# Kernel optimization log

Hardware: AMD Instinct MI355X
Metric: run time of the kernel (lower is better)

## Reference

```python
"""One inference step (prompt group + sample group) of a YOCO-style hybrid decoder trunk.

Layer pattern (DEPTH layers): the first N_A_LAYERS layers are [pre-RMSNorm -> chunked causal gMLP
spatial-gating mixer (A)] + [pre-RMSNorm -> squared-ReLU MLP]; the remaining N_B_LAYERS layers are
[pre-RMSNorm -> native sparse attention mixer (B)] + [pre-RMSNorm -> squared-ReLU MLP]. All branch K/V of
mixer B (compressed-branch rows, selection-branch rows, window-branch rows) are projected ONCE from the
residual stream after the last A layer (including its MLP) and shared by every B layer.

Inputs:
  x_prompt     (BATCH, SEQ, D_MODEL)                    positions 0..SEQ-1
  x_sample     (DEC_BATCH, DEC_SEQ, D_MODEL)            positions PAST_LEN..PAST_LEN+DEC_SEQ-1
  cache_kv     (N_POOL, PAGE_SIZE, 4, N_KV, HEAD_DIM)   paged shared rows [k_cmp, v_cmp, k_slc, v_slc]
  state_kv_win (DEC_BATCH, min(WINDOW, PAST_LEN), 2, N_KV, HEAD_DIM)  last window rows [k_win, v_win]
  page_table   (DEC_BATCH, PAST_LEN // PAGE_SIZE) int32 logical -> physical page
  weights (see setup_inputs)
Returns (y_prompt, y_sample, kv_prompt, win_prompt, kv_sample, win_sample, v_a_sample):
  y_prompt   (BATCH, SEQ, D_MODEL)
  y_sample   (DEC_BATCH, DEC_SEQ, D_MODEL)
  kv_prompt  (BATCH, SEQ, 4, N_KV, HEAD_DIM)             new paged-cache rows written by the prompt
  win_prompt (BATCH, min(WINDOW, SEQ), 2, N_KV, HEAD_DIM) window buffer left by the prompt
  kv_sample  (DEC_BATCH, DEC_SEQ, 4, N_KV, HEAD_DIM)     new paged-cache rows of the sample tokens
  win_sample (DEC_BATCH, min(WINDOW, PAST_LEN), 2, N_KV, HEAD_DIM) updated window buffer
  v_a_sample (N_A_LAYERS, DEC_BATCH, DEC_SEQ, D_A)       normalised gMLP v rows of the newly opened chunk
"""
import jax
import jax.numpy as jnp
from jax import lax

D_MODEL = 2048
BATCH = 2
SEQ = 4096
DEPTH = 2
DEC_BATCH = 32
DEC_SEQ = 1
PAST_LEN = 8192
PAGE_SIZE = 128

N_A_LAYERS = DEPTH // 2
N_B_LAYERS = DEPTH - N_A_LAYERS
CHUNK = 128
D_A = D_MODEL
A_GROUPS = 16
A_GROUP_DIM = D_A // A_GROUPS
HEAD_DIM = 128
N_HEADS = D_MODEL // HEAD_DIM
N_KV = 2
Q_PER_KV = N_HEADS // N_KV
CMP_STRIDE = 16
CMP_BLOCK = 2 * CMP_STRIDE
SLC_BLOCK = 64
N_SELECT = 16
WINDOW = 512
N_BRANCH = 3
KV_ALIGN = 64
ROT_DIM = HEAD_DIM // 4
ROPE_THETA = 500000.0
Q_BLOCK = 128
D_FF = 4 * D_MODEL
EPS = 1e-6
NEG = -1e30
FORCE_BONUS = 1e4


def rms_norm(x, g):
    xf = x.astype(jnp.float32)
    y = xf * lax.rsqrt(jnp.mean(xf * xf, axis=-1, keepdims=True) + EPS)
    return (y * g.astype(jnp.float32)).astype(x.dtype)


def rope(x, pos):
    inv = ROPE_THETA ** (-jnp.arange(0, ROT_DIM, 2, dtype=jnp.float32) / ROT_DIM)
    ang = pos.astype(jnp.float32)[:, None] * inv[None, :]
    cos = jnp.cos(ang)[None, :, None, :]
    sin = jnp.sin(ang)[None, :, None, :]
    xr = x[..., :ROT_DIM].astype(jnp.float32)
    x1, x2 = xr[..., :ROT_DIM // 2], xr[..., ROT_DIM // 2:]
    rot = jnp.concatenate([x1 * cos - x2 * sin, x2 * cos + x1 * sin], axis=-1).astype(x.dtype)
    return jnp.concatenate([rot, x[..., ROT_DIM:]], axis=-1)


def sqrelu_mlp(x, g, w_up, w_down):
    h = rms_norm(x, g) @ w_up
    return x + jnp.square(jax.nn.relu(h)) @ w_down


def chunk_gmlp(x, g, w_in, v_g, w_s, b_s, w_out):
    B, T, _ = x.shape
    z = jax.nn.gelu(rms_norm(x, g) @ w_in)
    u, v = z[..., :D_A], z[..., D_A:]
    v = rms_norm(v, v_g)
    pad = (-T) % CHUNK
    nc = (T + pad) // CHUNK
    vc = jnp.pad(v, ((0, 0), (0, pad), (0, 0))).reshape(B, nc, CHUNK, A_GROUPS, A_GROUP_DIM)
    causal = jnp.tril(jnp.ones((CHUNK, CHUNK), dtype=bool))
    ws = jnp.where(causal[None], w_s, 0.0)
    mixed = jnp.einsum('gts,bcsgd->bctgd', ws, vc) + b_s.T[None, None, :, :, None]
    mixed = mixed.reshape(B, nc * CHUNK, D_A)[:, :T]
    return x + (u * mixed) @ w_out, v


def shared_kv_rows(h, pos, kv_g, w_kv, k_norm):
    B, T, _ = h.shape
    kv = (rms_norm(h, kv_g) @ w_kv).reshape(B, T, 6, N_KV, HEAD_DIM)
    k_slc = rope(rms_norm(kv[:, :, 2], k_norm[1]), pos)
    k_win = rope(rms_norm(kv[:, :, 4], k_norm[2]), pos)
    paged = jnp.stack([kv[:, :, 0], kv[:, :, 1], k_slc, kv[:, :, 3]], axis=2)
    win = jnp.stack([k_win, kv[:, :, 5]], axis=2)
    return paged, win


def compress(rows, pe, w1, w2):
    B, Tk = rows.shape[:2]
    sub = rows.reshape(B, Tk // CMP_STRIDE, CMP_STRIDE, N_KV, HEAD_DIM)
    first = jnp.einsum('bnrgd,rde->bnge', sub, w1[:CMP_STRIDE])
    second = jnp.einsum('bnrgd,rde->bnge', sub, w1[CMP_STRIDE:])
    bias = jnp.einsum('rd,rde->e', pe, w1)
    h = jax.nn.silu(first[:, :-1] + second[:, 1:] + bias)
    return h @ w2


def nsa_keys(rows, cmp_pe, cmp_w1, cmp_w2, k_norm):
    B, Tp = rows.shape[:2]
    kc = compress(rows[:, :, 0], cmp_pe[0], cmp_w1[0], cmp_w2[0])
    vc = compress(rows[:, :, 1], cmp_pe[1], cmp_w1[1], cmp_w2[1])
    n_cmp = kc.shape[1]
    cmp_pos = jnp.arange(n_cmp) * CMP_STRIDE + CMP_BLOCK - 1
    kc = rope(rms_norm(kc, k_norm[0]), cmp_pos)
    n_slc = Tp // SLC_BLOCK
    kb = rows[:, :, 2].reshape(B, n_slc, SLC_BLOCK, N_KV, HEAD_DIM).transpose(0, 3, 1, 2, 4)
    vb = rows[:, :, 3].reshape(B, n_slc, SLC_BLOCK, N_KV, HEAD_DIM).transpose(0, 3, 1, 2, 4)
    ci = jnp.arange(n_cmp)[:, None] * CMP_STRIDE
    sj = jnp.arange(n_slc)[None, :] * SLC_BLOCK
    overlap = ((ci < sj + SLC_BLOCK) & (ci + CMP_BLOCK > sj)).astype(jnp.float32)
    return kc, vc, cmp_pos, kb, vb, overlap


def nsa_queries(h, pos, g, w_in, q_g):
    B, T, _ = h.shape
    z = rms_norm(h, g) @ w_in
    q = z[..., :N_HEADS * HEAD_DIM].reshape(B, T, N_HEADS, HEAD_DIM)
    q = rope(rms_norm(q, q_g), pos)
    gates = jax.nn.sigmoid(z[..., N_HEADS * HEAD_DIM:].astype(jnp.float32)).astype(h.dtype)
    return q, gates.reshape(B, T, N_HEADS, N_BRANCH)


def nsa_attend(q, qpos, gates, kc, vc, cmp_pos, kb, vb, overlap, kw, vw, kw_pos):
    B, Tq = q.shape[:2]
    scale = HEAD_DIM ** -0.5
    qg = q.reshape(B, Tq, N_KV, Q_PER_KV, HEAD_DIM)
    t = qpos[:, None]
    s_c = jnp.einsum('bqgrd,bngd->bqgrn', qg, kc).astype(jnp.float32) * scale
    m_c = (cmp_pos[None, :] <= t)[None, :, None, None, :]
    p_c = jnp.where(m_c, jax.nn.softmax(jnp.where(m_c, s_c, NEG), axis=-1), 0.0)
    o_c = jnp.einsum('bqgrn,bngd->bqgrd', p_c.astype(vc.dtype), vc)
    imp = jnp.einsum('bqgn,ns->bqgs', p_c.sum(axis=3), overlap)
    n_slc = kb.shape[2]
    blk = jnp.arange(n_slc)[None, :]
    cur = t // SLC_BLOCK
    causal = (blk * SLC_BLOCK <= t)[None, :, None, :]
    forced = ((blk == 0) | (blk == cur) | (blk == cur - 1))[None, :, None, :]
    score = jnp.where(causal, imp + jnp.where(forced, FORCE_BONUS, 0.0), NEG)
    k_sel = min(N_SELECT, n_slc)
    vals, idx = lax.top_k(score, k_sel)
    sel_ok = vals > 0.5 * NEG
    idx_t = idx.transpose(0, 2, 1, 3).reshape(B, N_KV, Tq * k_sel)
    bi = jnp.arange(B)[:, None, None]
    gi = jnp.arange(N_KV)[None, :, None]
    ks = kb[bi, gi, idx_t].reshape(B, N_KV, Tq, k_sel, SLC_BLOCK, HEAD_DIM)
    vs = vb[bi, gi, idx_t].reshape(B, N_KV, Tq, k_sel, SLC_BLOCK, HEAD_DIM)
    s_s = jnp.einsum('bqgrd,bgqkld->bqgrkl', qg, ks).astype(jnp.float32) * scale
    tok = idx[..., None] * SLC_BLOCK + jnp.arange(SLC_BLOCK)
    m_s = sel_ok[..., None] & (tok <= qpos[None, :, None, None, None])
    s_s = jnp.where(m_s[:, :, :, None], s_s, NEG).reshape(B, Tq, N_KV, Q_PER_KV, k_sel * SLC_BLOCK)
    p_s = jax.nn.softmax(s_s, axis=-1).reshape(B, Tq, N_KV, Q_PER_KV, k_sel, SLC_BLOCK)
    o_s = jnp.einsum('bqgrkl,bgqkld->bqgrd', p_s.astype(vs.dtype), vs)
    s_w = jnp.einsum('bqgrd,bkgd->bqgrk', qg, kw).astype(jnp.float32) * scale
    dist = t - kw_pos[None, :]
    m_w = ((dist >= 0) & (dist < WINDOW) & (kw_pos[None, :] >= 0))[None, :, None, None, :]
    p_w = jax.nn.softmax(jnp.where(m_w, s_w, NEG), axis=-1)
    o_w = jnp.einsum('bqgrk,bkgd->bqgrd', p_w.astype(vw.dtype), vw)
    g = gates.reshape(B, Tq, N_KV, Q_PER_KV, N_BRANCH)
    out = g[..., 0:1] * o_c + g[..., 1:2] * o_s + g[..., 2:3] * o_w
    return out.reshape(B, Tq, N_HEADS, HEAD_DIM)


def nsa_prompt(q, gates, keys, win):
    B, T = q.shape[:2]
    win_pad = jnp.pad(win, ((0, 0), (WINDOW, 0), (0, 0), (0, 0), (0, 0)))

    def one_block(qb):
        s = qb * Q_BLOCK
        qpos = s + jnp.arange(Q_BLOCK)
        q_b = lax.dynamic_slice_in_dim(q, s, Q_BLOCK, axis=1)
        g_b = lax.dynamic_slice_in_dim(gates, s, Q_BLOCK, axis=1)
        w_b = lax.dynamic_slice_in_dim(win_pad, s, Q_BLOCK + WINDOW, axis=1)
        kw_pos = s - WINDOW + jnp.arange(Q_BLOCK + WINDOW)
        return nsa_attend(q_b, qpos, g_b, *keys, w_b[:, :, 0], w_b[:, :, 1], kw_pos)

    out = lax.map(one_block, jnp.arange(T // Q_BLOCK))
    return out.transpose(1, 0, 2, 3, 4).reshape(B, T, N_HEADS, HEAD_DIM)


def setup_inputs(seed: int = 0) -> dict:
    key = jax.random.key(seed)
    ks = jax.random.split(key, 24)
    n_pages = PAST_LEN // PAGE_SIZE
    n_pool = (5 * DEC_BATCH * n_pages + 3) // 4
    win_keep = min(WINDOW, PAST_LEN)

    def nrm(k, shape, scale):
        return scale * jax.random.normal(k, shape, jnp.float32)

    def gain(k, shape):
        return 1.0 + 0.02 * jax.random.normal(k, shape, jnp.float32)

    page_table = jax.random.permutation(ks[4], n_pool)[:DEC_BATCH * n_pages]
    page_table = page_table.reshape(DEC_BATCH, n_pages).astype(jnp.int32)
    return {
        'x_prompt': nrm(ks[0], (BATCH, SEQ, D_MODEL), 1.0),
        'x_sample': nrm(ks[1], (DEC_BATCH, DEC_SEQ, D_MODEL), 1.0),
        'cache_kv': nrm(ks[2], (n_pool, PAGE_SIZE, 4, N_KV, HEAD_DIM), 1.0),
        'state_kv_win': nrm(ks[3], (DEC_BATCH, win_keep, 2, N_KV, HEAD_DIM), 1.0),
        'page_table': page_table,
        'a_norm': gain(ks[5], (N_A_LAYERS, D_MODEL)),
        'a_w_in': nrm(ks[6], (N_A_LAYERS, D_MODEL, 2 * D_A), D_MODEL ** -0.5),
        'a_v_norm': gain(ks[7], (N_A_LAYERS, D_A)),
        'a_w_s': nrm(ks[8], (N_A_LAYERS, A_GROUPS, CHUNK, CHUNK), CHUNK ** -0.5),
        'a_b_s': gain(ks[9], (N_A_LAYERS, A_GROUPS, CHUNK)),
        'a_w_out': nrm(ks[10], (N_A_LAYERS, D_A, D_MODEL), D_A ** -0.5),
        'mlp_norm': gain(ks[11], (DEPTH, D_MODEL)),
        'mlp_w_up': nrm(ks[12], (DEPTH, D_MODEL, D_FF), D_MODEL ** -0.5),
        'mlp_w_down': nrm(ks[13], (DEPTH, D_FF, D_MODEL), D_FF ** -0.5),
        'kv_norm': gain(ks[14], (D_MODEL,)),
        'w_kv': nrm(ks[15], (D_MODEL, 6 * N_KV * HEAD_DIM), D_MODEL ** -0.5),
        'cmp_pe': nrm(ks[16], (2, CMP_BLOCK, HEAD_DIM), 0.1),
        'cmp_w1': nrm(ks[17], (2, CMP_BLOCK, HEAD_DIM, HEAD_DIM), (CMP_BLOCK * HEAD_DIM) ** -0.5),
        'cmp_w2': nrm(ks[18], (2, HEAD_DIM, HEAD_DIM), HEAD_DIM ** -0.5),
        'k_norm': gain(ks[19], (3, HEAD_DIM)),
        'b_norm': gain(ks[20], (N_B_LAYERS, D_MODEL)),
        'b_w_in': nrm(ks[21], (N_B_LAYERS, D_MODEL, N_HEADS * HEAD_DIM + N_BRANCH * N_HEADS), D_MODEL ** -0.5),
        'b_q_norm': gain(ks[22], (N_B_LAYERS, HEAD_DIM)),
        'b_w_out': nrm(ks[23], (N_B_LAYERS, N_HEADS * HEAD_DIM, D_MODEL), (N_HEADS * HEAD_DIM) ** -0.5),
    }


def reference(x_prompt, x_sample, cache_kv, state_kv_win, page_table, a_norm, a_w_in, a_v_norm,
              a_w_s, a_b_s, a_w_out, mlp_norm, mlp_w_up, mlp_w_down, kv_norm, w_kv, cmp_pe,
              cmp_w1, cmp_w2, k_norm, b_norm, b_w_in, b_q_norm, b_w_out):
    bp, T = x_prompt.shape[:2]
    bd, td = x_sample.shape[:2]
    past_len = page_table.shape[1] * cache_kv.shape[1]
    win_keep_s = state_kv_win.shape[1]
    pos_p = jnp.arange(T)
    pos_s = past_len + jnp.arange(td)
    h_p, h_s = x_prompt, x_sample
    v_rows_s = []
    for layer in range(DEPTH):
        if layer < N_A_LAYERS:
            h_p, _ = chunk_gmlp(h_p, a_norm[layer], a_w_in[layer], a_v_norm[layer],
                                a_w_s[layer], a_b_s[layer], a_w_out[layer])
            h_s, v_s = chunk_gmlp(h_s, a_norm[layer], a_w_in[layer], a_v_norm[layer],
                                  a_w_s[layer], a_b_s[layer], a_w_out[layer])
            v_rows_s.append(v_s)
        else:
            if layer == N_A_LAYERS:
                kv_p, win_p = shared_kv_rows(h_p, pos_p, kv_norm, w_kv, k_norm)
                kv_s, win_s = shared_kv_rows(h_s, pos_s, kv_norm, w_kv, k_norm)
                pad_p = (-T) % KV_ALIGN
                rows_p = jnp.pad(kv_p, ((0, 0), (0, pad_p), (0, 0), (0, 0), (0, 0)))
                keys_p = nsa_keys(rows_p, cmp_pe, cmp_w1, cmp_w2, k_norm)
                past = cache_kv[page_table].reshape(bd, past_len, 4, N_KV, HEAD_DIM)
                pad_s = (-(past_len + td)) % KV_ALIGN
                rows_s = jnp.concatenate(
                    [past, kv_s, jnp.zeros((bd, pad_s, 4, N_KV, HEAD_DIM), past.dtype)], axis=1)
                keys_s = nsa_keys(rows_s, cmp_pe, cmp_w1, cmp_w2, k_norm)
                win_all_s = jnp.concatenate([state_kv_win, win_s], axis=1)
                kw_pos_s = past_len - win_keep_s + jnp.arange(win_keep_s + td)
            j = layer - N_A_LAYERS
            q, g = nsa_queries(h_p, pos_p, b_norm[j], b_w_in[j], b_q_norm[j])
            o = nsa_prompt(q, g, keys_p, win_p)
            h_p = h_p + o.reshape(bp, T, N_HEADS * HEAD_DIM) @ b_w_out[j]
            q, g = nsa_queries(h_s, pos_s, b_norm[j], b_w_in[j], b_q_norm[j])
            o = nsa_attend(q, pos_s, g, *keys_s, win_all_s[:, :, 0], win_all_s[:, :, 1], kw_pos_s)
            h_s = h_s + o.reshape(bd, td, N_HEADS * HEAD_DIM) @ b_w_out[j]
        h_p = sqrelu_mlp(h_p, mlp_norm[layer], mlp_w_up[layer], mlp_w_down[layer])
        h_s = sqrelu_mlp(h_s, mlp_norm[layer], mlp_w_up[layer], mlp_w_down[layer])
    win_new_p = win_p[:, T - min(WINDOW, T):]
    win_new_s = win_all_s[:, td:]
    v_a_s = jnp.stack(v_rows_s, axis=0)
    return (h_p, h_s, kv_p, win_new_p, kv_s, win_new_s, v_a_s)
```

## Files before the change

kernel.hip:

```cpp
#include <hip/hip_runtime.h>
#include <cstdio>
#include <cstdint>

#define GAS __attribute__((address_space(1)))
#define LAS __attribute__((address_space(3)))
typedef unsigned short bf16;
typedef short bf16x8 __attribute__((ext_vector_type(8)));
typedef float f32x4 __attribute__((ext_vector_type(4)));
typedef float f32x2 __attribute__((ext_vector_type(2)));
typedef float f32x16 __attribute__((ext_vector_type(16)));
typedef unsigned u32x4 __attribute__((ext_vector_type(4)));
typedef unsigned u32x2 __attribute__((ext_vector_type(2)));

constexpr int D = 2048, T = 4096, MP = 8192, MS = 32, DFF = 8192, NKVQ = 3840, HD = 128;
constexpr int PASTL = 8192, NPAGE = 64;
constexpr float EPS = 1e-6f;
constexpr size_t O_YP = 0, O_YS = 16777216, O_KVP = 16842752, O_WINP = 25231360, O_KVS = 25755648, O_WINS = 25788416, O_VAS = 34177024;
constexpr int LDS_BYTES = 147456;
constexpr int MISC_OFF = 139264;
constexpr int NT = 512;

__device__ __forceinline__ unsigned f2bf(float f) { unsigned u = __builtin_bit_cast(unsigned, f); return (u + 0x7fffu + ((u >> 16) & 1u)) >> 16; }
__device__ __forceinline__ unsigned pk2(float lo, float hi) { unsigned r; asm("v_cvt_pk_bf16_f32 %0, %1, %2" : "=v"(r) : "v"(lo), "v"(hi)); return r; }
__device__ __forceinline__ float readlane_f(float v, int l) { return __builtin_bit_cast(float, __builtin_amdgcn_readlane(__builtin_bit_cast(int, v), l)); }
__device__ __forceinline__ float bf2f(unsigned b) { return __builtin_bit_cast(float, b << 16); }
__device__ __forceinline__ float wave_sum(float v) {
#pragma unroll
    for (int o = 1; o < 64; o <<= 1) v += __shfl_xor(v, o);
    return v;
}
__device__ __forceinline__ float wave_max(float v) {
#pragma unroll
    for (int o = 1; o < 64; o <<= 1) v = fmaxf(v, __shfl_xor(v, o));
    return v;
}
__device__ __forceinline__ float gelu_t(float x) { const float y2 = (2.0f * 0.7978845608028654f * 1.4426950408889634f) * (x + 0.044715f * x * x * x); const float e = __builtin_amdgcn_exp2f(y2); return x - x * __builtin_amdgcn_rcpf(e + 1.f); }
__device__ __forceinline__ float silu_f(float x) { return x * __builtin_amdgcn_rcpf(1.f + __builtin_amdgcn_exp2f(-1.4426950408889634f * x)); }
__device__ __forceinline__ float sigmoid_f(float x) { return __builtin_amdgcn_rcpf(1.f + __builtin_amdgcn_exp2f(-1.4426950408889634f * x)); }
__device__ __forceinline__ int tid_opaque() { int t = threadIdx.x; asm volatile("" : "+v"(t)); return t; }
#define LDS_WAIT() asm volatile("s_waitcnt lgkmcnt(0)" ::: "memory")
#define VM_WAIT() asm volatile("s_waitcnt vmcnt(0)" ::: "memory")

#define XB_TMO      128
#define XB_XCNT(j)  (256  + 64 * (j))
#define XB_XSUB(j)  (1280 + 64 * (j))
#define XB_XGEN(j)  (2304 + 64 * (j))
#define XB_TOP      3328
#define XB_TOPGEN   3392
#define XCD_BAR_WORDS 3456
#define XB_SPIN_CAP (1u << 18)

__device__ __forceinline__ unsigned xb_ld(unsigned* p)              { return __hip_atomic_load(p, __ATOMIC_RELAXED, __HIP_MEMORY_SCOPE_AGENT); }
__device__ __forceinline__ unsigned xb_add(unsigned* p, unsigned v) { return __hip_atomic_fetch_add(p, v, __ATOMIC_RELAXED, __HIP_MEMORY_SCOPE_AGENT); }
__device__ __forceinline__ unsigned xb_xcc_id() { return (unsigned)__builtin_amdgcn_s_getreg((3 << 11) | 20) & 0xFu; }
#define XB_SPIN(cond, bar) do { unsigned _sp = 0; while (cond) { __builtin_amdgcn_s_sleep(1); \
    if ((++_sp & 255u) == 0u) { if (xb_ld(&(bar)[XB_TMO])) break; if (_sp > XB_SPIN_CAP) { atomicAdd(&(bar)[XB_TMO], 1u); break; } } } } while (0)

struct XcdBarrier {
    unsigned* bar; unsigned x;
    volatile LAS unsigned* st;
};

__device__ __forceinline__ XcdBarrier xcd_barrier_post(unsigned* bar, volatile LAS unsigned* st) {
    XcdBarrier b; b.bar = bar; b.x = xb_xcc_id(); b.st = st;
    if (threadIdx.x == 0) (void)xb_add(&bar[XB_XCNT(b.x)], 1u);
    return b;
}
__device__ __forceinline__ void xcd_barrier_complete(unsigned* bar, unsigned x, unsigned& nloc, unsigned& nx) {
    const unsigned G = gridDim.x * gridDim.y * gridDim.z;
    unsigned sum, cnt, mine, sp = 0u;
    for (;;) {
        sum = 0u; cnt = 0u; mine = 0u;
#pragma unroll
        for (unsigned j = 0; j < 16; ++j) { const unsigned c = xb_ld(&bar[XB_XCNT(j)]); sum += c; cnt += (c > 0u) ? 1u : 0u; mine = (j == x) ? c : mine; }
        if (sum == G) break;
        __builtin_amdgcn_s_sleep(1);
        if ((++sp & 255u) == 0u) { if (xb_ld(&bar[XB_TMO])) break; if (sp > XB_SPIN_CAP) { atomicAdd(&bar[XB_TMO], 1u); break; } }
    }
    nloc = mine > 0u ? mine : 1u; nx = cnt > 0u ? cnt : 1u;
}

__device__ __forceinline__ void xcd_barrier(const XcdBarrier& b) {
    asm volatile("s_waitcnt vmcnt(0)" ::: "memory");
    __syncthreads();
    if (threadIdx.x == 0) {
        unsigned* bar = b.bar;
        __builtin_amdgcn_s_waitcnt(0);
        unsigned nloc = b.st[0], nx = b.st[1];
        if (nloc == 0u) { xcd_barrier_complete(bar, b.x, nloc, nx); b.st[0] = nloc; b.st[1] = nx; }
        const unsigned old = xb_add(&bar[XB_XSUB(b.x)], 1u);
        const unsigned gen = old / nloc;
        if (old + 1u == (gen + 1u) * nloc) {
            __builtin_amdgcn_fence(__ATOMIC_RELEASE, "agent");
            asm volatile("s_waitcnt vmcnt(0)" ::: "memory");
            const unsigned og = xb_add(&bar[XB_TOP], 1u);
            const unsigned tg = og / nx;
            if (og + 1u == (tg + 1u) * nx) xb_add(&bar[XB_TOPGEN], 1u);
            else XB_SPIN(xb_ld(&bar[XB_TOPGEN]) == tg, bar);
            __builtin_amdgcn_fence(__ATOMIC_ACQUIRE, "agent");
            xb_add(&bar[XB_XGEN(b.x)], 1u);
            asm volatile("s_waitcnt vmcnt(0)" ::: "memory");
        } else {
            XB_SPIN(xb_ld(&bar[XB_XGEN(b.x)]) == gen, bar);
            __builtin_amdgcn_fence(__ATOMIC_ACQUIRE, "agent");
            asm volatile("s_waitcnt vmcnt(0)" ::: "memory");
        }
    }
    __syncthreads();
}

namespace pg8 {
#define PG8_LAS __attribute__((address_space(3)))
typedef unsigned short bf16_t;
constexpr int BM = 256, BK = 64, HALF = 128, HTB = HALF * BK * 2  , STAGE_BYTES = 8 * HTB, NXCD = 8, WGM = 8;

__host__ __device__ __forceinline__ int lds_byte(int r, int c) { const int st = (r >> 4) * 2 + (c >> 5), rr = r & 15, cc = c & 31, ob = rr * 64 + cc * 2; return st * 1024 + (ob ^ (((ob >> 9) & 1) << 5)); }
__host__ __device__ __forceinline__ void stage_rc(int b, int& R, int& C) { const int st = b / 1024, sb = b % 1024, swz = sb ^ (((sb >> 9) & 1) << 5); R = (st >> 1) * 16 + swz / 64; C = (st & 1) * 32 + (swz % 64) / 2; }
__host__ __device__ __forceinline__ int perm32(int rho) { const int n = rho >> 4, i = rho & 15; return 8 * (i >> 2) + 4 * n + (i & 3); }

struct Unit { int pm, pn; };
struct Gemm { const bf16_t* A; const bf16_t* Bt; int M, N, K, lda, ldb; };

struct StaticOrder {
    int nM, nN, nwg, G, c;
    __host__ __device__ void init(int M, int N, int G_, int c_) { nM = M / BM; nN = N / BM; nwg = nM * nN; G = G_; c = c_; }
    __host__ __device__ bool next(int i, Unit& u) const {
        const long L = (long)i * G + c; if (L >= nwg) return false;
        int wgid = (int)L; { const int q = nwg / NXCD, r = nwg % NXCD, xcd = wgid % NXCD, off = wgid / NXCD; wgid = (xcd < r ? xcd * (q + 1) : r * (q + 1) + (xcd - r) * q) + off; }
        const int nig = WGM * nN, gid = wgid / nig, fm = gid * WGM, gsz = (nM - fm) < WGM ? (nM - fm) : WGM;
        u.pm = fm + ((wgid % nig) % gsz); u.pn = (wgid % nig) / gsz; return true;
    }
    __device__ __forceinline__ void a_ready(const Unit&) const {}
    __device__ __forceinline__ void done(const Unit&) const {}
};
struct SplitOrder : StaticOrder {
    int nA, perB;
    __device__ __forceinline__ bool next(int i, Unit& u) const {
        long L; if (c >= nA) { if (i >= perB) return false; L = (long)(c - nA) + (long)(G - nA) * i; } else { if (i >= 1) return false; L = (long)perB * (G - nA) + c; }
        if (L >= nwg) return false;
        int wgid = (int)L; { const int q = nwg / NXCD, r = nwg % NXCD, xcd = wgid % NXCD, off = wgid / NXCD; wgid = (xcd < r ? xcd * (q + 1) : r * (q + 1) + (xcd - r) * q) + off; }
        const int nig = WGM * nN, gid = wgid / nig, fm = gid * WGM, gsz = (nM - fm) < WGM ? (nM - fm) : WGM;
        u.pm = fm + ((wgid % nig) % gsz); u.pn = (wgid % nig) / gsz; return true;
    }
};
struct DiagOrder {
    int nunits, per, G, c;
    __device__ __forceinline__ bool next(int i, Unit& u) const { const int L = i * G + c; if (L >= nunits) return false; u.pm = L; u.pn = L / per; return true; }
    __device__ __forceinline__ void a_ready(const Unit&) const {}
    __device__ __forceinline__ void done(const Unit&) const {}
};

template <class Epi, class Sched, bool ALIGN_EPI = false, bool SP2 = false>
__device__ __forceinline__ void gemm_phase(PG8_LAS unsigned char* lds, const Gemm g, const Sched& S, const Epi& E) {
    const int tid = tid_opaque(), wid = __builtin_amdgcn_readfirstlane(tid >> 6), lane = tid & 63, wr = wid >> 2, wc = wid & 3, fr = lane & 15, fq = lane >> 4;
    const int K = g.K, nt = K / BK;
    unsigned voffA[2], voffB[2];
#pragma unroll
    for (int i = 0; i < 2; ++i) { int R, C; stage_rc(tid * 16 + i * 8192, R, C); const int Rb = Epi::PERM ? ((R & ~31) + perm32(R & 31)) : R;
        voffA[i] = (unsigned)(R * g.lda + C) * 2u; voffB[i] = (unsigned)(Rb * g.ldb + C) * 2u; }
    const size_t kstep = (size_t)(BK * 2);
    const size_t hstepA = (size_t)HALF * g.lda * 2, hstepB = (size_t)HALF * g.ldb * 2;
    const size_t tstepA = 2 * hstepA, tstepB = 2 * hstepB;
    const unsigned ldsw = (unsigned)wid * 1024u;
    const int aoff = lds_byte(wr * 64 + fr, fq * 8), boff = lds_byte(wc * 32 + fr, fq * 8);
#define PG8_SA(b, h) (((b) * 2 + (h)) * HTB)
#define PG8_SB(b, h) ((4 + (b) * 2 + (h)) * HTB)
#define PG8_STAGE(bufoff, gbase, voff) do { _Pragma("unroll") for (int _i = 0; _i < 2; ++_i) \
        __builtin_amdgcn_global_load_lds((const unsigned*)((const char*)(gbase) + (voff)[_i]), (PG8_LAS unsigned*)(lds + (bufoff) + ldsw + _i * 8192), 16, 0, 0); } while (0)
#define PG8_LDA(dst, b, h) do { _Pragma("unroll") for (int m = 0; m < 4; ++m) _Pragma("unroll") for (int k = 0; k < 2; ++k) dst[m][k] = *(const PG8_LAS bf16x8*)(lds + PG8_SA(b, h) + aoff + m * 2048 + k * 1024); } while (0)
#define PG8_LDB(dst, b, h) do { _Pragma("unroll") for (int n = 0; n < 2; ++n) _Pragma("unroll") for (int k = 0; k < 2; ++k) dst[n][k] = *(const PG8_LAS bf16x8*)(lds + PG8_SB(b, h) + boff + n * 2048 + k * 1024); } while (0)
#define PG8_MMA(ai, bj, At, Bt) do { __builtin_amdgcn_s_setprio(1); _Pragma("unroll") for (int m = 0; m < 4; ++m) _Pragma("unroll") for (int n = 0; n < 2; ++n) _Pragma("unroll") for (int k = 0; k < 2; ++k) \
        acc[ai][bj][m][n] = __builtin_amdgcn_mfma_f32_16x16x32_bf16(Bt[n][k], At[m][k], acc[ai][bj][m][n], 0, 0, 0); __builtin_amdgcn_s_setprio(0); } while (0)
#define PG8_WAIT_V(n) asm volatile("s_waitcnt vmcnt(" #n ")" ::: "memory")
#define PG8_WAIT_L(n) asm volatile("s_waitcnt lgkmcnt(" #n ")" ::: "memory")
#define PG8_BAR __builtin_amdgcn_s_barrier()
#define PG8_SCHED __builtin_amdgcn_sched_barrier(0)
    Unit cur, nxt; int ui = 0;
    if (!S.next(0, cur)) return;
    f32x4 acc[2][2][4][2];
    E.init(acc, cur, wr, wc, fr, fq);
    bf16x8 At[4][2], B0[2][2], B1[2][2];
    const char* cA = (const char*)g.A + (size_t)cur.pm * tstepA; const char* cB = (const char*)g.Bt + (size_t)cur.pn * tstepB;
    S.a_ready(cur);
    if constexpr (SP2) {
        PG8_STAGE(PG8_SB(0, 0), cB, voffB); PG8_STAGE(PG8_SB(0, 1), cB + hstepB, voffB); PG8_STAGE(PG8_SA(0, 0), cA, voffA); PG8_STAGE(PG8_SA(0, 1), cA + hstepA, voffA);
        if (wr == 1) PG8_BAR;
        PG8_WAIT_V(2); PG8_BAR;
        PG8_STAGE(PG8_SB(1, 0), cB + kstep, voffB); PG8_STAGE(PG8_SA(1, 0), cA + kstep, voffA); PG8_STAGE(PG8_SB(1, 1), cB + hstepB + kstep, voffB);
        PG8_WAIT_V(6); PG8_BAR;
    } else {
        PG8_STAGE(PG8_SB(0, 0), cB, voffB); PG8_STAGE(PG8_SA(0, 0), cA, voffA); PG8_STAGE(PG8_SB(0, 1), cB + hstepB, voffB); PG8_STAGE(PG8_SA(0, 1), cA + hstepA, voffA);
        if (wr == 1) PG8_BAR;
        PG8_WAIT_V(4); PG8_BAR;
        PG8_STAGE(PG8_SB(1, 0), cB + kstep, voffB); PG8_STAGE(PG8_SA(1, 0), cA + kstep, voffA); PG8_STAGE(PG8_SB(1, 1), cB + hstepB + kstep, voffB);
        PG8_WAIT_V(6); PG8_BAR;
    }
    for (;;) {
        const bool has_next = S.next(ui + 1, nxt);
        const char* nA = has_next ? (const char*)g.A + (size_t)nxt.pm * tstepA : cA; const char* nB = has_next ? (const char*)g.Bt + (size_t)nxt.pn * tstepB : cB;
        for (int t = 0; t < nt; t += 2) {
            const bool last = (t == nt - 2);
            const char* a1 = cA + (size_t)(t + 1) * kstep;
            const char* a2 = last ? nA : cA + (size_t)(t + 2) * kstep; const char* b2 = last ? nB : cB + (size_t)(t + 2) * kstep;
            const char* a3 = a2 + kstep; const char* b3 = b2 + kstep;
            if (last && has_next) S.a_ready(nxt);
            if constexpr (SP2) {
            PG8_LDB(B0, 0, 0); PG8_LDB(B1, 0, 1); PG8_SCHED; PG8_LDA(At, 0, 0); PG8_STAGE(PG8_SA(1, 1), a1 + hstepA, voffA);
            PG8_WAIT_V(8); PG8_WAIT_L(0); PG8_BAR; PG8_MMA(0, 0, At, B0); PG8_MMA(0, 1, At, B1); PG8_BAR; PG8_SCHED;
            PG8_LDA(At, 0, 1); PG8_STAGE(PG8_SB(0, 0), b2, voffB); PG8_STAGE(PG8_SB(0, 1), b2 + hstepB, voffB); PG8_STAGE(PG8_SA(0, 0), a2, voffA);
            PG8_WAIT_V(8); PG8_WAIT_L(0); PG8_BAR; PG8_MMA(1, 0, At, B0); PG8_MMA(1, 1, At, B1); PG8_BAR; PG8_SCHED;
            PG8_LDB(B0, 1, 0); PG8_LDB(B1, 1, 1); PG8_SCHED; PG8_LDA(At, 1, 0); PG8_STAGE(PG8_SA(0, 1), a2 + hstepA, voffA);
            PG8_WAIT_V(8); PG8_WAIT_L(0); PG8_BAR; PG8_MMA(0, 0, At, B0); PG8_MMA(0, 1, At, B1); PG8_BAR; PG8_SCHED;
            PG8_LDA(At, 1, 1); PG8_STAGE(PG8_SB(1, 0), b3, voffB); PG8_STAGE(PG8_SB(1, 1), b3 + hstepB, voffB); PG8_STAGE(PG8_SA(1, 0), a3, voffA);
            PG8_WAIT_V(8); PG8_WAIT_L(0); PG8_BAR; PG8_MMA(1, 0, At, B0); PG8_MMA(1, 1, At, B1); PG8_BAR; PG8_SCHED;
            } else {
            PG8_LDB(B0, 0, 0); PG8_SCHED; PG8_LDA(At, 0, 0); PG8_STAGE(PG8_SA(1, 1), a1 + hstepA, voffA);
            PG8_WAIT_L(8); PG8_BAR; PG8_WAIT_L(0); PG8_MMA(0, 0, At, B0); PG8_BAR; PG8_SCHED;
            PG8_LDB(B1, 0, 1); PG8_STAGE(PG8_SB(0, 0), b2, voffB);
            PG8_BAR; PG8_WAIT_L(0); PG8_MMA(0, 1, At, B1); PG8_BAR;
            PG8_LDA(At, 0, 1); PG8_STAGE(PG8_SA(0, 0), a2, voffA);
            PG8_BAR; PG8_WAIT_L(0); PG8_MMA(1, 0, At, B0); PG8_BAR; PG8_SCHED;
            PG8_STAGE(PG8_SB(0, 1), b2 + hstepB, voffB);
            PG8_WAIT_V(6); PG8_BAR; PG8_MMA(1, 1, At, B1); PG8_BAR;
            PG8_LDB(B0, 1, 0); PG8_SCHED; PG8_LDA(At, 1, 0); PG8_STAGE(PG8_SA(0, 1), a2 + hstepA, voffA);
            PG8_WAIT_L(8); PG8_BAR; PG8_WAIT_L(0); PG8_MMA(0, 0, At, B0); PG8_BAR; PG8_SCHED;
            PG8_LDB(B1, 1, 1); PG8_STAGE(PG8_SB(1, 0), b3, voffB);
            PG8_BAR; PG8_WAIT_L(0); PG8_MMA(0, 1, At, B1); PG8_BAR;
            PG8_LDA(At, 1, 1); PG8_STAGE(PG8_SA(1, 0), a3, voffA);
            PG8_BAR; PG8_WAIT_L(0); PG8_MMA(1, 0, At, B0); PG8_BAR; PG8_SCHED;
            PG8_STAGE(PG8_SB(1, 1), b3 + hstepB, voffB);
            PG8_WAIT_V(6); PG8_BAR; PG8_MMA(1, 1, At, B1); PG8_BAR;
            }
        }
        if constexpr (ALIGN_EPI) { if (wr == 0) PG8_BAR; }
        E(acc, cur, wr, wc, fr, fq); S.done(cur);
        if (!has_next) break;
        E.init(acc, nxt, wr, wc, fr, fq);
        cur = nxt; cA = nA; cB = nB; ++ui;
        if constexpr (ALIGN_EPI) { if (wr == 1) PG8_BAR; }
    }
    PG8_WAIT_V(0);
    if constexpr (!ALIGN_EPI) { if (wr == 0) PG8_BAR; }
    PG8_BAR;
#undef PG8_SA
#undef PG8_SB
#undef PG8_STAGE
#undef PG8_LDA
#undef PG8_LDB
#undef PG8_MMA
#undef PG8_WAIT_V
#undef PG8_WAIT_L
#undef PG8_BAR
#undef PG8_SCHED
}
}

struct Params {
    const void* in[24]; float* out; unsigned char* ws;
    __device__ __forceinline__ const float* x_p() const { return (const float*)in[0]; }
    __device__ __forceinline__ const float* x_s() const { return (const float*)in[1]; }
    __device__ __forceinline__ const float* cache() const { return (const float*)in[2]; }
    __device__ __forceinline__ const float* state() const { return (const float*)in[3]; }
    __device__ __forceinline__ const int* ptab() const { return (const int*)in[4]; }
    __device__ __forceinline__ const float* a_norm() const { return (const float*)in[5]; }
    __device__ __forceinline__ const float* a_w_in() const { return (const float*)in[6]; }
    __device__ __forceinline__ const float* a_v_norm() const { return (const float*)in[7]; }
    __device__ __forceinline__ const float* a_w_s() const { return (const float*)in[8]; }
    __device__ __forceinline__ const float* a_b_s() const { return (const float*)in[9]; }
    __device__ __forceinline__ const float* a_w_out() const { return (const float*)in[10]; }
    __device__ __forceinline__ const float* mlp_norm() const { return (const float*)in[11]; }
    __device__ __forceinline__ const float* mlp_w_up() const { return (const float*)in[12]; }
    __device__ __forceinline__ const float* mlp_w_down() const { return (const float*)in[13]; }
    __device__ __forceinline__ const float* kv_norm() const { return (const float*)in[14]; }
    __device__ __forceinline__ const float* w_kv() const { return (const float*)in[15]; }
    __device__ __forceinline__ const float* cmp_pe() const { return (const float*)in[16]; }
    __device__ __forceinline__ const float* cmp_w1() const { return (const float*)in[17]; }
    __device__ __forceinline__ const float* cmp_w2() const { return (const float*)in[18]; }
    __device__ __forceinline__ const float* k_norm() const { return (const float*)in[19]; }
    __device__ __forceinline__ const float* b_norm() const { return (const float*)in[20]; }
    __device__ __forceinline__ const float* b_w_in() const { return (const float*)in[21]; }
    __device__ __forceinline__ const float* b_q_norm() const { return (const float*)in[22]; }
    __device__ __forceinline__ const float* b_w_out() const { return (const float*)in[23]; }
    __device__ __forceinline__ unsigned* bar() const { return (unsigned*)(ws + 0ull); }
    __device__ __forceinline__ bf16* W_ain() const { return (bf16*)(ws + 65536ull); }
    __device__ __forceinline__ bf16* W_aout() const { return (bf16*)(ws + 16842752ull); }
    __device__ __forceinline__ bf16* W_up0() const { return (bf16*)(ws + 25231360ull); }
    __device__ __forceinline__ bf16* W_up1() const { return (bf16*)(ws + 58785792ull); }
    __device__ __forceinline__ bf16* W_dn0() const { return (bf16*)(ws + 92340224ull); }
    __device__ __forceinline__ bf16* W_dn1() const { return (bf16*)(ws + 125894656ull); }
    __device__ __forceinline__ bf16* W_kvq() const { return (bf16*)(ws + 159449088ull); }
    __device__ __forceinline__ bf16* W_bout() const { return (bf16*)(ws + 175177728ull); }
    __device__ __forceinline__ bf16* W_cmp() const { return (bf16*)(ws + 183566336ull); }
    __device__ __forceinline__ bf16* XB() const { return (bf16*)(ws + 185663488ull); }
    __device__ __forceinline__ bf16* U() const { return (bf16*)(ws + 219217920ull); }
    __device__ __forceinline__ bf16* V() const { return (bf16*)(ws + 252772352ull); }
    __device__ __forceinline__ bf16* GT() const { return (bf16*)(ws + 286326784ull); }
    __device__ __forceinline__ bf16* H1B() const { return (bf16*)(ws + 319881216ull); }
    __device__ __forceinline__ bf16* ACT() const { return (bf16*)(ws + 353435648ull); }
    __device__ __forceinline__ bf16* H2B() const { return (bf16*)(ws + 487653376ull); }
    __device__ __forceinline__ bf16* QN() const { return (bf16*)(ws + 521207808ull); }
    __device__ __forceinline__ bf16* KSLC() const { return (bf16*)(ws + 554762240ull); }
    __device__ __forceinline__ bf16* KWIN() const { return (bf16*)(ws + 558956544ull); }
    __device__ __forceinline__ bf16* VSLCT() const { return (bf16*)(ws + 563150848ull); }
    __device__ __forceinline__ bf16* VWINT() const { return (bf16*)(ws + 567345152ull); }
    __device__ __forceinline__ bf16* KC() const { return (bf16*)(ws + 571539456ull); }
    __device__ __forceinline__ bf16* VCT() const { return (bf16*)(ws + 571801600ull); }
    __device__ __forceinline__ bf16* OB() const { return (bf16*)(ws + 572063744ull); }
    __device__ __forceinline__ bf16* H3B() const { return (bf16*)(ws + 605618176ull); }
    __device__ __forceinline__ bf16* ACMP() const { return (bf16*)(ws + 639172608ull); }
    __device__ __forceinline__ bf16* ACMPS() const { return (bf16*)(ws + 647561216ull); }
    __device__ __forceinline__ float* x_ssq() const { return (float*)(ws + 915996672ull); }
    __device__ __forceinline__ float* v_ssq() const { return (float*)(ws + 917045248ull); }
    __device__ __forceinline__ float* H1() const { return (float*)(ws + 918093824ull); }
    __device__ __forceinline__ float* h1_ssq() const { return (float*)(ws + 985202688ull); }
    __device__ __forceinline__ float* H2() const { return (float*)(ws + 986251264ull); }
    __device__ __forceinline__ float* h2_ssq() const { return (float*)(ws + 1053360128ull); }
    __device__ __forceinline__ float* WINF() const { return (float*)(ws + 1054408704ull); }
    __device__ __forceinline__ float* QRAW() const { return (float*)(ws + 1071185920ull); }
    __device__ __forceinline__ float* GATE() const { return (float*)(ws + 1138294784ull); }
    __device__ __forceinline__ float* H3() const { return (float*)(ws + 1146683392ull); }
    __device__ __forceinline__ float* h3_ssq() const { return (float*)(ws + 1213792256ull); }
    __device__ __forceinline__ float* FCMP() const { return (float*)(ws + 1214840832ull); }
    __device__ __forceinline__ float* FCMPS() const { return (float*)(ws + 1216937984ull); }
    __device__ __forceinline__ float* ROPE() const { return (float*)(ws + 1284046848ull); }
    __device__ __forceinline__ float* CBIAS() const { return (float*)(ws + 1285099520ull); }
    __device__ __forceinline__ bf16* XSB() const { return (bf16*)(ws + 1285132288ull); }
    __device__ __forceinline__ bf16* GTS() const { return (bf16*)(ws + 1285263360ull); }
    __device__ __forceinline__ bf16* H1SB() const { return (bf16*)(ws + 1285394432ull); }
    __device__ __forceinline__ bf16* ACTS() const { return (bf16*)(ws + 1285525504ull); }
    __device__ __forceinline__ bf16* H2SB() const { return (bf16*)(ws + 1286049792ull); }
    __device__ __forceinline__ bf16* OSB() const { return (bf16*)(ws + 1286180864ull); }
    __device__ __forceinline__ bf16* H3SB() const { return (bf16*)(ws + 1286311936ull); }
    __device__ __forceinline__ float* xs_ssq() const { return (float*)(ws + 1286443008ull); }
    __device__ __forceinline__ float* US() const { return (float*)(ws + 1286451200ull); }
    __device__ __forceinline__ float* VS() const { return (float*)(ws + 1286713344ull); }
    __device__ __forceinline__ float* H1S() const { return (float*)(ws + 1286975488ull); }
    __device__ __forceinline__ float* h1s_ssq() const { return (float*)(ws + 1287237632ull); }
    __device__ __forceinline__ float* H2S() const { return (float*)(ws + 1287245824ull); }
    __device__ __forceinline__ float* h2s_ssq() const { return (float*)(ws + 1287507968ull); }
    __device__ __forceinline__ float* KVQS() const { return (float*)(ws + 1287516160ull); }
    __device__ __forceinline__ float* QS() const { return (float*)(ws + 1288007680ull); }
    __device__ __forceinline__ float* GS() const { return (float*)(ws + 1288269824ull); }
    __device__ __forceinline__ float* KCS() const { return (float*)(ws + 1288278016ull); }
    __device__ __forceinline__ float* VCS() const { return (float*)(ws + 1305055232ull); }
    __device__ __forceinline__ float* H3S() const { return (float*)(ws + 1321832448ull); }
    __device__ __forceinline__ float* h3s_ssq() const { return (float*)(ws + 1322094592ull); }
    __device__ __forceinline__ float* OSFC() const { return (float*)(ws + 1322102784ull); }
    __device__ __forceinline__ float* OSFW() const { return (float*)(ws + 1322364928ull); }
    __device__ __forceinline__ int* SELG() const { return (int*)(ws + 1322627072ull); }
    __device__ __forceinline__ float* FCMP8() const { return (float*)(ws + 1322631168ull); }
    __device__ __forceinline__ float* CBIASF() const { return (float*)(ws + 1339408384ull); }
};
constexpr size_t WS_TOTAL = 1339412480ull;

__device__ __forceinline__ float row_rs(const float* part, int row, int fq) {
    const GAS f32x4* q = (const GAS f32x4*)(part + (size_t)row * 32 + fq * 8);
    const f32x4 a = q[0], b = q[1];
    float s = ((a.x + a.y) + (a.z + a.w)) + ((b.x + b.y) + (b.z + b.w));
    s += __shfl_xor(s, 16); s += __shfl_xor(s, 32);
    return rsqrtf(s * (1.0f / 2048.0f) + EPS);
}
struct EpiA1 {
    static constexpr bool PERM = true;
    bf16* U; bf16* V; const float* ssq_in; float* vssq;
    __device__ __forceinline__ void init(f32x4 (&acc)[2][2][4][2], const pg8::Unit&, int, int, int, int) const {
#pragma unroll
        for (int a = 0; a < 2; ++a)
#pragma unroll
            for (int b = 0; b < 2; ++b)
#pragma unroll
                for (int m = 0; m < 4; ++m)
#pragma unroll
                    for (int n = 0; n < 2; ++n) acc[a][b][m][n] = (f32x4){0.f, 0.f, 0.f, 0.f}; }
    __device__ __forceinline__ void operator()(const f32x4 (&acc)[2][2][4][2], const pg8::Unit& u, int wr, int wc, int fr, int fq) const {
        const int row0 = u.pm * 256 + wr * 64 + fr; const bool isv = u.pn >= 8;
        bf16* base = isv ? V : U; const int colt = (isv ? u.pn - 8 : u.pn) * 256 + wc * 32 + 8 * fq;
#pragma unroll
        for (int ai = 0; ai < 2; ++ai)
#pragma unroll
            for (int m = 0; m < 4; ++m) { const int row = row0 + ai * 128 + m * 16; const float rs = row_rs(ssq_in, row, fq); float q = 0.f;
                bf16* rowp = base + (size_t)row * 2048 + colt;
#pragma unroll
                for (int bj = 0; bj < 2; ++bj) { f32x4 v0 = acc[ai][bj][m][0] * rs, v1 = acc[ai][bj][m][1] * rs;
#pragma unroll
                    for (int j = 0; j < 4; ++j) { v0[j] = gelu_t(v0[j]); v1[j] = gelu_t(v1[j]); q += v0[j] * v0[j] + v1[j] * v1[j]; }
                    u32x4 w; w.x = pk2(v0[0], v0[1]); w.y = pk2(v0[2], v0[3]); w.z = pk2(v1[0], v1[1]); w.w = pk2(v1[2], v1[3]);
                    *(GAS u32x4*)(rowp + bj * 128) = w; }
                q += __shfl_xor(q, 16); q += __shfl_xor(q, 32);
                if (isv && fq == 0) vssq[(size_t)row * 32 + (u.pn - 8) * 4 + wc] = q; }
    }
};
struct EpiUp {
    static constexpr bool PERM = true;
    bf16* O; int ldc; const float* ssq_in;
    __device__ __forceinline__ void init(f32x4 (&acc)[2][2][4][2], const pg8::Unit&, int, int, int, int) const {
#pragma unroll
        for (int a = 0; a < 2; ++a)
#pragma unroll
            for (int b = 0; b < 2; ++b)
#pragma unroll
                for (int m = 0; m < 4; ++m)
#pragma unroll
                    for (int n = 0; n < 2; ++n) acc[a][b][m][n] = (f32x4){0.f, 0.f, 0.f, 0.f}; }
    __device__ __forceinline__ void operator()(const f32x4 (&acc)[2][2][4][2], const pg8::Unit& u, int wr, int wc, int fr, int fq) const {
        const int row0 = u.pm * 256 + wr * 64 + fr; const int colt = u.pn * 256 + wc * 32 + 8 * fq;
#pragma unroll
        for (int ai = 0; ai < 2; ++ai)
#pragma unroll
            for (int m = 0; m < 4; ++m) { const int row = row0 + ai * 128 + m * 16; const float rs = row_rs(ssq_in, row, fq);
                bf16* rowp = O + (size_t)row * ldc + colt;
#pragma unroll
                for (int bj = 0; bj < 2; ++bj) { f32x4 v0 = acc[ai][bj][m][0] * rs, v1 = acc[ai][bj][m][1] * rs;
#pragma unroll
                    for (int j = 0; j < 4; ++j) { const float a = fmaxf(v0[j], 0.f), b = fmaxf(v1[j], 0.f); v0[j] = a * a; v1[j] = b * b; }
                    u32x4 w; w.x = pk2(v0[0], v0[1]); w.y = pk2(v0[2], v0[3]); w.z = pk2(v1[0], v1[1]); w.w = pk2(v1[2], v1[3]);
                    *(GAS u32x4*)(rowp + bj * 128) = w; } }
    }
};
struct EpiRes {
    static constexpr bool PERM = false;
    const float* base; float* out; bf16* ob; float* ssq;
    __device__ __forceinline__ void init(f32x4 (&acc)[2][2][4][2], const pg8::Unit& u, int wr, int wc, int fr, int fq) const {
        const int row0 = u.pm * 256 + wr * 64 + fr, col0 = u.pn * 256 + wc * 32 + 4 * fq;
#pragma unroll
        for (int ai = 0; ai < 2; ++ai)
#pragma unroll
            for (int m = 0; m < 4; ++m) { const size_t off = (size_t)(row0 + ai * 128 + m * 16) * 2048 + col0;
#pragma unroll
                for (int bj = 0; bj < 2; ++bj)
#pragma unroll
                    for (int n = 0; n < 2; ++n) acc[ai][bj][m][n] = *(const GAS f32x4*)(base + off + bj * 128 + n * 16); } }
    __device__ __forceinline__ void operator()(const f32x4 (&acc)[2][2][4][2], const pg8::Unit& u, int wr, int wc, int fr, int fq) const {
        const int row0 = u.pm * 256 + wr * 64 + fr, col0 = u.pn * 256 + wc * 32 + 4 * fq;
#pragma unroll
        for (int ai = 0; ai < 2; ++ai)
#pragma unroll
            for (int m = 0; m < 4; ++m) { const int row = row0 + ai * 128 + m * 16; const size_t off = (size_t)row * 2048 + col0; float q = 0.f;
#pragma unroll
                for (int bj = 0; bj < 2; ++bj)
#pragma unroll
                    for (int n = 0; n < 2; ++n) { const f32x4 o = acc[ai][bj][m][n];
                        *(GAS f32x4*)(out + off + bj * 128 + n * 16) = o;
                        if (ob) { u32x2 w; w.x = pk2(o[0], o[1]); w.y = pk2(o[2], o[3]); *(GAS u32x2*)(ob + off + bj * 128 + n * 16) = w; }
                        q += (o[0] * o[0] + o[1] * o[1]) + (o[2] * o[2] + o[3] * o[3]); }
                q += __shfl_xor(q, 16); q += __shfl_xor(q, 32);
                if (ssq && fq == 0) ssq[(size_t)row * 32 + u.pn * 4 + wc] = q; }
    }
};
struct EpiKvq {
    static constexpr bool PERM = false;
    float *kvp, *winf, *qraw, *gate; const float* ssq_in; bf16* acmp;
    __device__ __forceinline__ void init(f32x4 (&acc)[2][2][4][2], const pg8::Unit&, int, int, int, int) const {
#pragma unroll
        for (int a = 0; a < 2; ++a)
#pragma unroll
            for (int b = 0; b < 2; ++b)
#pragma unroll
                for (int m = 0; m < 4; ++m)
#pragma unroll
                    for (int n = 0; n < 2; ++n) acc[a][b][m][n] = (f32x4){0.f, 0.f, 0.f, 0.f}; }
    __device__ __forceinline__ void operator()(const f32x4 (&acc)[2][2][4][2], const pg8::Unit& u, int wr, int wc, int fr, int fq) const {
        float* base; int ld, c0;
        if (u.pn < 4) { base = kvp; ld = 1024; c0 = u.pn * 256; } else if (u.pn < 6) { base = winf; ld = 512; c0 = (u.pn - 4) * 256; }
        else if (u.pn < 14) { base = qraw; ld = 2048; c0 = (u.pn - 6) * 256; } else { base = gate; ld = 256; c0 = 0; }
        const int row0 = u.pm * 256 + wr * 64 + fr, col0 = c0 + wc * 32 + 4 * fq;
#pragma unroll
        for (int ai = 0; ai < 2; ++ai)
#pragma unroll
            for (int m = 0; m < 4; ++m) { const int row = row0 + ai * 128 + m * 16; const float rs = row_rs(ssq_in, row, fq); float* rowp = base + (size_t)row * ld + col0;
#pragma unroll
                for (int bj = 0; bj < 2; ++bj)
#pragma unroll
                    for (int n = 0; n < 2; ++n) { const f32x4 v = acc[ai][bj][m][n] * rs; *(GAS f32x4*)(rowp + bj * 128 + n * 16) = v;
                        if (u.pn < 2) {
                            const int b = row >> 12, t = row & 4095; u32x2 w; w.x = pk2(v[0], v[1]); w.y = pk2(v[2], v[3]);
                            *(GAS u32x2*)(acmp + ((size_t)(u.pn * 1024 + (b * 2 + bj) * 256 + (t >> 4))) * 2048 + (t & 15) * 128 + wc * 32 + n * 16 + 4 * fq) = w; } } }
    }
};
struct EpiPlain {
    static constexpr bool PERM = false;
    float* C;
    __device__ __forceinline__ void init(f32x4 (&acc)[2][2][4][2], const pg8::Unit&, int, int, int, int) const {
#pragma unroll
        for (int a = 0; a < 2; ++a)
#pragma unroll
            for (int b = 0; b < 2; ++b)
#pragma unroll
                for (int m = 0; m < 4; ++m)
#pragma unroll
                    for (int n = 0; n < 2; ++n) acc[a][b][m][n] = (f32x4){0.f, 0.f, 0.f, 0.f}; }
    __device__ __forceinline__ void operator()(const f32x4 (&acc)[2][2][4][2], const pg8::Unit& u, int wr, int wc, int fr, int fq) const {
        const int row0 = u.pm * 256 + wr * 64 + fr, col0 = wc * 32 + 4 * fq;
#pragma unroll
        for (int ai = 0; ai < 2; ++ai)
#pragma unroll
            for (int m = 0; m < 4; ++m) { float* rowp = C + (size_t)(row0 + ai * 128 + m * 16) * 256 + col0;
#pragma unroll
                for (int bj = 0; bj < 2; ++bj)
#pragma unroll
                    for (int n = 0; n < 2; ++n) *(GAS f32x4*)(rowp + bj * 128 + n * 16) = acc[ai][bj][m][n]; }
    }
};

struct SkEpi { int mode; const float* ssq_in; float* f0; float* f1; const float* base; bf16* b0; float* ssq_out; };
__device__ __forceinline__ void skinny_gemm(LAS unsigned char* lds, const bf16* A, int K, const bf16* Bt, int N, const SkEpi e, int first = 0) {
    const int tid = tid_opaque(), wave = tid >> 6, lane = tid & 63, G = (int)gridDim.x - first, bx = (int)blockIdx.x - first;
    if (bx < 0 || bx >= N / 32) return;
    LAS float* red = (LAS float*)lds;
    LAS float* rst = (LAS float*)(lds + 8 * 32 * 33 * 4);
    if (e.ssq_in) { const int row = tid >> 4, sub = tid & 15; const GAS f32x4* q = (const GAS f32x4*)(e.ssq_in + row * 64 + sub * 4); const f32x4 a = q[0];
        float s = (a.x + a.y) + (a.z + a.w); s += __shfl_xor(s, 1); s += __shfl_xor(s, 2); s += __shfl_xor(s, 4); s += __shfl_xor(s, 8);
        if (sub == 0) rst[row] = rsqrtf(s * (1.0f / 2048.0f) + EPS); }
    else if (tid < 32) rst[tid] = 1.0f;
    __syncthreads();
    const int r = lane & 31, h = lane >> 5, kw = K / 8;
    for (int u = bx; u < N / 32; u += G) {
        const int n0 = u * 32;
        const GAS bf16* ap = (const GAS bf16*)A + (size_t)r * K + wave * kw + h * 32;
        const GAS bf16* bp = (const GAS bf16*)Bt + (size_t)(n0 + r) * K + wave * kw + h * 32;
        f32x16 acc;
#pragma unroll
        for (int i = 0; i < 16; ++i) acc[i] = 0.f;
        for (int k = 0; k < kw; k += 256) {
            bf16x8 a[16], b[16];
#pragma unroll
            for (int j = 0; j < 16; ++j) { a[j] = *(const GAS bf16x8*)(ap + k + 64 * (j >> 2) + 8 * (j & 3)); b[j] = *(const GAS bf16x8*)(bp + k + 64 * (j >> 2) + 8 * (j & 3)); }
#pragma unroll
            for (int j = 0; j < 16; ++j) acc = __builtin_amdgcn_mfma_f32_32x32x16_bf16(a[j], b[j], acc, 0, 0, 0);
        }
#pragma unroll
        for (int q = 0; q < 16; ++q) red[wave * (32 * 33) + ((q & 3) + 8 * (q >> 2) + 4 * h) * 33 + r] = acc[q];
        __syncthreads();
        const int j = tid & 31, i0 = tid >> 5;
#pragma unroll
        for (int ii = 0; ii < 2; ++ii) { const int i = i0 + 16 * ii; float v = 0.f;
#pragma unroll
            for (int w = 0; w < 8; ++w) v += red[w * (32 * 33) + i * 33 + j];
            const int col = n0 + j; const float rs = rst[i]; float o = 0.f;
            if (e.mode == 0) { e.f0[(size_t)i * N + col] = v * rs; }
            else if (e.mode == 1) { const float z = gelu_t(v * rs); if (col < 2048) e.f0[i * 2048 + col] = z; else e.f1[i * 2048 + col - 2048] = z; }
            else if (e.mode == 2) { o = e.base[(size_t)i * N + col] + v; e.f0[(size_t)i * N + col] = o; if (e.b0) e.b0[(size_t)i * N + col] = (bf16)f2bf(o); }
            else { const float a = fmaxf(v * rs, 0.f); e.b0[(size_t)i * N + col] = (bf16)f2bf(a * a); }
            if (e.mode == 2 && e.ssq_out) { float q = o * o; q += __shfl_xor(q, 1); q += __shfl_xor(q, 2); q += __shfl_xor(q, 4); q += __shfl_xor(q, 8); q += __shfl_xor(q, 16);
                if (j == 0) e.ssq_out[i * 64 + u] = q; } }
        __syncthreads();
    }
}

__device__ __forceinline__ void norm_rope2(float& a, float& b, const float* gain, const float* rope_row, int lane, bool do_rope) {
    const float ss = wave_sum(a * a + b * b); const float r = rsqrtf(ss * (1.0f / 128.0f) + EPS);
    a = a * r * gain[2 * lane]; b = b * r * gain[2 * lane + 1];
    if (do_rope) {
        const float pa = __shfl_xor(a, 8), pb = __shfl_xor(b, 8);
        if (lane < 16) { const int i = 2 * (lane & 7); const float c0 = rope_row[i], c1 = rope_row[i + 1], s0 = rope_row[16 + i], s1 = rope_row[16 + i + 1];
            if (lane < 8) { a = a * c0 - pa * s0; b = b * c1 - pb * s1; } else { a = a * c0 + pa * s0; b = b * c1 + pb * s1; } }
    }
}

__device__ __forceinline__ void transpose_item(const float* W, const float* gain, int K, int Nv, int ldw, bf16* WT, int row_off, int nblk, LAS float* scr, int item, int lane) {
    const int kb = item / nblk, nb = item % nblk, k0 = 64 * kb, n0 = 64 * nb; const int nn = n0 + 4 * (lane & 15), kq = lane >> 4;
    f32x4 v[16];
#pragma unroll
    for (int jx = 0; jx < 16; ++jx) { v[jx] = (f32x4){0.f, 0.f, 0.f, 0.f}; if (nn < Nv) v[jx] = __builtin_nontemporal_load((const GAS f32x4*)(W + (size_t)(k0 + 4 * jx + kq) * ldw + nn)); }
#pragma unroll
    for (int jx = 0; jx < 16; ++jx) { const int kk = 4 * jx + kq; const float gg = gain ? gain[k0 + kk] : 1.0f; LAS float* d = scr + kk * 65 + 4 * (lane & 15);
        d[0] = v[jx].x * gg; d[1] = v[jx].y * gg; d[2] = v[jx].z * gg; d[3] = v[jx].w * gg; }
    LDS_WAIT(); asm volatile("" ::: "memory");
#pragma unroll
    for (int jj = 0; jj < 8; ++jj) { const int id = lane + 64 * jj, n = id >> 3, ck = id & 7; const LAS float* s = scr + (8 * ck) * 65 + n;
        u32x4 o; o.x = pk2(s[0 * 65], s[1 * 65]); o.y = pk2(s[2 * 65], s[3 * 65]); o.z = pk2(s[4 * 65], s[5 * 65]); o.w = pk2(s[6 * 65], s[7 * 65]);
        *(GAS u32x4*)(WT + (size_t)(row_off + n0 + n) * K + k0 + 8 * ck) = o; }
    LDS_WAIT(); asm volatile("" ::: "memory");
}
__device__ __forceinline__ void row_to_bf16_ssq(const float* xrow, bf16* orow, float* slots, int nslots, int lane) {
    const GAS f32x4* xr = (const GAS f32x4*)xrow + lane; f32x4 v[8]; float s = 0.f;
#pragma unroll
    for (int j = 0; j < 8; ++j) { v[j] = xr[64 * j]; s += (v[j].x * v[j].x + v[j].y * v[j].y) + (v[j].z * v[j].z + v[j].w * v[j].w); }
    s = wave_sum(s);
    GAS unsigned long long* o8 = (GAS unsigned long long*)orow + lane;
#pragma unroll
    for (int j = 0; j < 8; ++j) o8[64 * j] = (unsigned long long)pk2(v[j].x, v[j].y) | ((unsigned long long)pk2(v[j].z, v[j].w) << 32);
    if (lane < nslots) slots[lane] = lane == 0 ? s : 0.f;
}
__device__ __forceinline__ void late_weights(const Params& p, LAS unsigned char* lds, int part, int wg, int nwg) {
    const int tid = tid_opaque(), wave = tid >> 6, lane = tid & 63; LAS float* scr = (LAS float*)(lds + wave * 16640);
    const int n = part == 0 ? 1024 + 4096 : 4096;
    for (int it = wg * 8 + wave; it < n; it += nwg * 8) { int r = it;
#define TR(W_, g_, WT_, K_, Nv_, ldw_, roff_, nblk_) { const int cnt = ((K_) / 64) * (nblk_); if (r < cnt) { transpose_item(W_, g_, K_, Nv_, ldw_, WT_, roff_, nblk_, scr, r, lane); continue; } r -= cnt; }
        if (part == 0) { TR(p.b_w_out(), nullptr, p.W_bout(), 2048, 2048, 2048, 0, 32)
                         TR(p.mlp_w_up() + (size_t)2048 * 8192, p.mlp_norm() + 2048, p.W_up1(), 2048, 8192, 8192, 0, 128) }
        else { TR(p.mlp_w_down() + (size_t)8192 * 2048, nullptr, p.W_dn1(), 8192, 2048, 2048, 0, 32) }
#undef TR
    }
}
__device__ __forceinline__ void cmp_stream_gemm(const Params& p, LAS unsigned char* lds) {
    const int tid = tid_opaque(), wave = tid >> 6, lane = tid & 63, c4 = lane >> 4, i = lane & 15, G = gridDim.x;
    unsigned sg[8], sl[8];
#pragma unroll
    for (int k = 0; k < 8; ++k) { const int id = tid + NT * k, n = id >> 4, q = id & 15; sg[k] = (unsigned)(n * 2048 + q * 8); sl[k] = (unsigned)(n * 256 + ((q ^ (n & 15)) * 16)); }
    for (int bp = blockIdx.x; bp < 512; bp += G) {
        const int cc = (bp >> 1) & 1, g = bp & 1, rem = bp >> 2, b = rem >> 2, q8 = rem & 3;
        const int n0 = (q8 * 8 + wave) * 16, pos0 = 16 * (n0 + i); const int page = p.ptab()[b * NPAGE + (pos0 >> 7)];
        const float* arow = p.cache() + ((size_t)page * 128 + (pos0 & 127)) * 1024 + cc * 256 + g * 128 + 8 * c4;
        const bf16* wsrc = p.W_cmp() + (size_t)cc * 256 * 2048;
        f32x4 acc[16];
#pragma unroll
        for (int nt = 0; nt < 16; ++nt) acc[nt] = (f32x4){0.f, 0.f, 0.f, 0.f};
        f32x4 ac[8], an[8]; u32x4 wb[8];
#define CS_BAR() do { asm volatile("s_waitcnt lgkmcnt(0)" ::: "memory"); __builtin_amdgcn_s_barrier(); asm volatile("" ::: "memory"); } while (0)
#pragma unroll
        for (int ks = 0; ks < 4; ++ks) { ac[2 * ks] = __builtin_nontemporal_load((const GAS f32x4*)(arow + 32 * ks)); ac[2 * ks + 1] = __builtin_nontemporal_load((const GAS f32x4*)(arow + 32 * ks + 4)); }
#pragma unroll
        for (int k = 0; k < 8; ++k) wb[k] = *(const GAS u32x4*)(wsrc + sg[k]);
#pragma unroll
        for (int k = 0; k < 8; ++k) *(LAS u32x4*)(lds + sl[k]) = wb[k];
        CS_BAR();
        for (int r = 0; r < 16; ++r) { const int buf = (r & 1) * 65536;
            if (r + 1 < 16) {
#pragma unroll
                for (int k = 0; k < 8; ++k) wb[k] = *(const GAS u32x4*)(wsrc + (r + 1) * 128 + sg[k]);
#pragma unroll
                for (int ks = 0; ks < 4; ++ks) { an[2 * ks] = __builtin_nontemporal_load((const GAS f32x4*)(arow + (size_t)(r + 1) * 1024 + 32 * ks)); an[2 * ks + 1] = __builtin_nontemporal_load((const GAS f32x4*)(arow + (size_t)(r + 1) * 1024 + 32 * ks + 4)); } }
#pragma unroll
            for (int ks = 0; ks < 4; ++ks) { u32x4 w; w.x = pk2(ac[2 * ks].x, ac[2 * ks].y); w.y = pk2(ac[2 * ks].z, ac[2 * ks].w); w.z = pk2(ac[2 * ks + 1].x, ac[2 * ks + 1].y); w.w = pk2(ac[2 * ks + 1].z, ac[2 * ks + 1].w);
                const bf16x8 af = __builtin_bit_cast(bf16x8, w);
#pragma unroll
                for (int nt = 0; nt < 16; ++nt) acc[nt] = __builtin_amdgcn_mfma_f32_16x16x32_bf16(*(const LAS bf16x8*)(lds + buf + (16 * nt + i) * 256 + (((4 * ks + c4) ^ i) * 16)), af, acc[nt], 0, 0, 0);
                asm volatile("" ::: "memory"); }
            if (r + 1 < 16) {
#pragma unroll
                for (int k = 0; k < 8; ++k) *(LAS u32x4*)(lds + (65536 - buf) + sl[k]) = wb[k];
#pragma unroll
                for (int k = 0; k < 8; ++k) ac[k] = an[k]; }
            CS_BAR(); }
#undef CS_BAR
        float* frow = p.FCMPS() + ((size_t)cc * 32768 + (size_t)(b * 2 + g) * 512 + n0 + i) * 256 + 4 * c4;
#pragma unroll
        for (int nt = 0; nt < 16; ++nt) *(GAS f32x4*)(frow + 16 * nt) = acc[nt];
    }
}
__device__ __forceinline__ void phase0(const Params& p, LAS unsigned char* lds) {
    const int tid = tid_opaque(), wave = tid >> 6, lane = tid & 63; const int gw = blockIdx.x * 8 + wave, NGW = gridDim.x * 8;
    LAS float* scr = (LAS float*)(lds + wave * 16640);
    constexpr int NITEMS = 2048 + 1024 + 2 * 4096 + 768 + 1152 + 4 * 64;
    for (int it = gw; it < NITEMS; it += NGW) {
        int r = it;
#define TR(W_, g_, WT_, K_, Nv_, ldw_, roff_, nblk_) { const int cnt = ((K_) / 64) * (nblk_); if (r < cnt) { transpose_item(W_, g_, K_, Nv_, ldw_, WT_, roff_, nblk_, scr, r, lane); continue; } r -= cnt; }
        TR(p.a_w_in(), p.a_norm(), p.W_ain(), 2048, 4096, 4096, 0, 64)
        TR(p.a_w_out(), nullptr, p.W_aout(), 2048, 2048, 2048, 0, 32)
        TR(p.mlp_w_up(), p.mlp_norm(), p.W_up0(), 2048, 8192, 8192, 0, 128)
        TR(p.mlp_w_down(), nullptr, p.W_dn0(), 8192, 2048, 2048, 0, 32)
        TR(p.w_kv(), p.kv_norm(), p.W_kvq(), 2048, 1536, 1536, 0, 24)
        TR(p.b_w_in(), p.b_norm(), p.W_kvq(), 2048, 2096, 2096, 1536, 36)
        TR(p.cmp_w1(), nullptr, p.W_cmp(), 2048, 128, 128, 0, 2)
        TR(p.cmp_w1() + (size_t)16 * 128 * 128, nullptr, p.W_cmp(), 2048, 128, 128, 128, 2)
        TR(p.cmp_w1() + (size_t)32 * 128 * 128, nullptr, p.W_cmp(), 2048, 128, 128, 256, 2)
        TR(p.cmp_w1() + (size_t)48 * 128 * 128, nullptr, p.W_cmp(), 2048, 128, 128, 384, 2)
#undef TR
    }
    for (int m = gw; m < MP; m += NGW) row_to_bf16_ssq(p.x_p() + (size_t)m * D, p.XB() + (size_t)m * D, p.x_ssq() + (size_t)m * 32, 32, lane);
    for (int m = gw; m < MS; m += NGW) row_to_bf16_ssq(p.x_s() + (size_t)m * D, p.XSB() + (size_t)m * D, p.xs_ssq() + (size_t)m * 64, 64, lane);
    for (int pos = gw; pos < 8208; pos += NGW) if (lane < 16) {
        const float inv = (float)pow(500000.0, -(double)(2 * lane) / 32.0); const float ang = (float)pos * inv;
        p.ROPE()[pos * 32 + lane] = (float)cos((double)ang); p.ROPE()[pos * 32 + 16 + lane] = (float)sin((double)ang); }
    for (int it = gw; it < 64; it += NGW) { const float* pe = p.cmp_pe() + (size_t)it * 128; const float* w = p.cmp_w1() + (size_t)it * 128 * 128; float a0 = 0.f, a1 = 0.f;
        for (int d = 0; d < 128; ++d) { const float x = pe[d]; a0 += x * w[d * 128 + lane]; a1 += x * w[d * 128 + 64 + lane]; }
        p.CBIAS()[it * 128 + lane] = a0; p.CBIAS()[it * 128 + 64 + lane] = a1; }
    for (int it = gw; it < MS * 128; it += NGW) { const int b = it >> 7, i0 = (it & 127) * 4; f32x4 v[8];
#pragma unroll
        for (int q = 0; q < 4; ++q) { const int i = i0 + q < 511 ? i0 + q : 510; const GAS f32x4* src = (const GAS f32x4*)(p.state() + ((size_t)b * 512 + i + 1) * 512) + lane; v[2 * q] = src[0]; v[2 * q + 1] = src[64]; }
#pragma unroll
        for (int q = 0; q < 4; ++q) if (i0 + q < 511) { GAS f32x4* dst = (GAS f32x4*)(p.out + O_WINS + ((size_t)b * 512 + i0 + q) * 512) + lane; dst[0] = v[2 * q]; dst[64] = v[2 * q + 1]; } }
}

__device__ __forceinline__ void gating_block(const Params& p, LAS unsigned char* lds) {
    const int tid = tid_opaque(), wave = tid >> 6, lane = tid & 63, c = lane >> 4, j = lane & 15, G = gridDim.x;
    LAS float* rvs = (LAS float*)(lds + 34816);
    const int tt = 16 * wave + j, nkk = (wave >> 1) + 1;
    int gcur = -1; bf16x8 wf[4]; float bias = 0.f; f32x2 gn = {0.f, 0.f};
    float rsv = 0.f; unsigned vw0[8], vw1[8]; u32x2 uu[8];
#define GT_LOAD(bi_) do { const int g_ = (bi_) & 15, m0_ = ((bi_) >> 4) * 128; \
        if (tid < 128) { const GAS f32x4* pp_ = (const GAS f32x4*)(p.v_ssq() + (size_t)(m0_ + tid) * 32); float s_ = 0.f; \
            _Pragma("unroll") for (int k = 0; k < 8; ++k) { const f32x4 x_ = pp_[k]; s_ += (x_.x + x_.y) + (x_.z + x_.w); } rsv = s_; } \
        _Pragma("unroll") for (int k = 0; k < 8; ++k) { const int idx_ = tid + NT * k, s2_ = (idx_ >> 6) * 2, d2_ = (idx_ & 63) * 2; \
            vw0[k] = *(const GAS unsigned*)(p.V() + (size_t)(m0_ + s2_) * 2048 + g_ * 128 + d2_); vw1[k] = *(const GAS unsigned*)(p.V() + (size_t)(m0_ + s2_ + 1) * 2048 + g_ * 128 + d2_); } \
        _Pragma("unroll") for (int dt = 0; dt < 8; ++dt) uu[dt] = *(const GAS u32x2*)(p.U() + (size_t)(m0_ + tt) * 2048 + g_ * 128 + 4 * c + 16 * dt); } while (0)
    int bi = blockIdx.x;
    if (bi < 1024) GT_LOAD(bi);
    for (; bi < 1024; bi += G) { const int g = bi & 15, m0 = (bi >> 4) * 128;
        if (g != gcur) { gcur = g;
#pragma unroll
            for (int kk = 0; kk < 4; ++kk) { f32x4 x0 = {0.f, 0.f, 0.f, 0.f}, x1 = {0.f, 0.f, 0.f, 0.f}; const int s0 = 32 * kk + 8 * c;
                if (kk < nkk) { const GAS f32x4* wp = (const GAS f32x4*)(p.a_w_s() + (size_t)(g * 128 + tt) * 128 + s0); x0 = wp[0]; x1 = wp[1]; }
                x0.x = s0 + 0 <= tt ? x0.x : 0.f; x0.y = s0 + 1 <= tt ? x0.y : 0.f; x0.z = s0 + 2 <= tt ? x0.z : 0.f; x0.w = s0 + 3 <= tt ? x0.w : 0.f;
                x1.x = s0 + 4 <= tt ? x1.x : 0.f; x1.y = s0 + 5 <= tt ? x1.y : 0.f; x1.z = s0 + 6 <= tt ? x1.z : 0.f; x1.w = s0 + 7 <= tt ? x1.w : 0.f;
                u32x4 w; w.x = pk2(x0.x, x0.y); w.y = pk2(x0.z, x0.w); w.z = pk2(x1.x, x1.y); w.w = pk2(x1.z, x1.w); wf[kk] = __builtin_bit_cast(bf16x8, w); }
            bias = p.a_b_s()[g * 128 + tt]; gn = *(const GAS f32x2*)(p.a_v_norm() + g * 128 + (tid & 63) * 2); }
        if (tid < 128) rvs[tid] = rsqrtf(rsv * (1.0f / 2048.0f) + EPS);
        __syncthreads();
#pragma unroll
        for (int k = 0; k < 8; ++k) { const int idx = tid + NT * k, s2 = (idx >> 6) * 2, d2 = (idx & 63) * 2; const unsigned w0 = vw0[k], w1 = vw1[k];
            const float r0 = rvs[s2], r1 = rvs[s2 + 1];
            *(LAS unsigned*)(lds + d2 * 272 + s2 * 2) = pk2(bf2f(w0 & 0xffffu) * r0 * gn.x, bf2f(w1 & 0xffffu) * r1 * gn.x);
            *(LAS unsigned*)(lds + (d2 + 1) * 272 + s2 * 2) = pk2(bf2f(w0 >> 16) * r0 * gn.y, bf2f(w1 >> 16) * r1 * gn.y); }
        u32x2 uc[8];
#pragma unroll
        for (int dt = 0; dt < 8; ++dt) uc[dt] = uu[dt];
        __syncthreads();
        if (bi + G < 1024) GT_LOAD(bi + G);
        f32x4 acc[8];
#pragma unroll
        for (int dt = 0; dt < 8; ++dt) acc[dt] = (f32x4){0.f, 0.f, 0.f, 0.f};
#pragma unroll
        for (int kk = 0; kk < 4; ++kk) if (kk < nkk) {
#pragma unroll
            for (int dt = 0; dt < 8; ++dt) acc[dt] = __builtin_amdgcn_mfma_f32_16x16x32_bf16(*(const LAS bf16x8*)(lds + (16 * dt + j) * 272 + (4 * kk + c) * 16), wf[kk], acc[dt], 0, 0, 0); }
        const size_t o0 = (size_t)(m0 + tt) * 2048 + g * 128 + 4 * c;
#pragma unroll
        for (int dt = 0; dt < 8; ++dt) { const u32x2 ux = uc[dt]; u32x2 w;
            w.x = pk2(bf2f(ux.x & 0xffffu) * (acc[dt][0] + bias), bf2f(ux.x >> 16) * (acc[dt][1] + bias)); w.y = pk2(bf2f(ux.y & 0xffffu) * (acc[dt][2] + bias), bf2f(ux.y >> 16) * (acc[dt][3] + bias));
            *(GAS u32x2*)(p.GT() + o0 + 16 * dt) = w; }
        __syncthreads();
    }
#undef GT_LOAD
}
__device__ __forceinline__ void sample_gating_row(const Params& p, int i, int lane) {
    const GAS f32x4* vr = (const GAS f32x4*)(p.VS() + (size_t)i * 2048) + lane; f32x4 v[8]; float s = 0.f;
#pragma unroll
    for (int j = 0; j < 8; ++j) { v[j] = vr[64 * j]; s += (v[j].x * v[j].x + v[j].y * v[j].y) + (v[j].z * v[j].z + v[j].w * v[j].w); }
    const float rv = rsqrtf(wave_sum(s) * (1.0f / 2048.0f) + EPS);
#pragma unroll
    for (int j = 0; j < 8; ++j) { const int col = 4 * (lane + 64 * j), g = col >> 7; const float w00 = p.a_w_s()[(size_t)g * 128 * 128], b0 = p.a_b_s()[g * 128];
        const f32x4 gn = *(const GAS f32x4*)(p.a_v_norm() + col); const f32x4 vn = v[j] * rv * gn; *(GAS f32x4*)(p.out + O_VAS + (size_t)i * 2048 + col) = vn;
        const f32x4 uu = *(const GAS f32x4*)(p.US() + (size_t)i * 2048 + col); const f32x4 o = uu * (vn * w00 + b0);
        u32x2 w; w.x = pk2(o.x, o.y); w.y = pk2(o.z, o.w); *(GAS u32x2*)(p.GTS() + (size_t)i * 2048 + col) = w; }
}

constexpr int CW_IMG = 34816, CW_BIAS = 4 * CW_IMG + 64;
__device__ __forceinline__ void cmp_w2_to_lds(const Params& p, LAS unsigned char* lds) {
    const int tid = tid_opaque();
    for (int k0 = 0; k0 < 32; k0 += 8) { float w0[8], w1[8];
#pragma unroll
        for (int k = 0; k < 8; ++k) { const int idx = tid + NT * (k0 + k), cm = idx >> 13, rem = idx & 8191, e2 = rem & 127, e = (rem >> 7) * 2;
            w0[k] = p.cmp_w2()[(size_t)cm * 16384 + e * 128 + e2]; w1[k] = p.cmp_w2()[(size_t)cm * 16384 + (e + 1) * 128 + e2]; }
#pragma unroll
        for (int k = 0; k < 8; ++k) { const int idx = tid + NT * (k0 + k), cm = idx >> 13, rem = idx & 8191, e2 = rem & 127, e = (rem >> 7) * 2;
            const unsigned h0 = f2bf(w0[k]), h1 = f2bf(w1[k]); const unsigned l0 = f2bf(w0[k] - bf2f(h0)), l1 = f2bf(w1[k] - bf2f(h1));
            *(LAS unsigned*)(lds + (2 * cm) * CW_IMG + e2 * 272 + e * 2) = h0 | (h1 << 16); *(LAS unsigned*)(lds + (2 * cm + 1) * CW_IMG + e2 * 272 + e * 2) = l0 | (l1 << 16); } }
    if (tid < 256) ((LAS float*)(lds + CW_BIAS))[tid] = p.CBIASF()[tid];
}
template <int NS> __device__ __forceinline__ void cmp_finish16(const float* Fk, const float* Fv, size_t sstride, int i0, int nvalid, const LAS unsigned char* lds, const float* knorm0, const float* rope, int lane, f32x4 (&kc)[8], f32x4 (&vc)[8]) {
    const int c = lane >> 4, j = lane & 15; const int row = i0 + j < nvalid ? i0 + j : nvalid - 1;
    const LAS float* bias = (const LAS float*)(lds + CW_BIAS);
    bf16x8 hkh[4], hkl[4], hvh[4], hvl[4];
#pragma unroll
    for (int kk = 0; kk < 4; ++kk) { const int e0 = 32 * kk + 8 * c; float xk[8], xv[8];
#pragma unroll
        for (int q = 0; q < 8; ++q) { xk[q] = bias[e0 + q]; xv[q] = bias[128 + e0 + q]; }
#pragma unroll 1
        for (int ks = 0; ks < NS; ++ks) { const float* fk = Fk + ks * sstride + (size_t)(row - i0) * 256 + e0; const float* fv = Fv + ks * sstride + (size_t)(row - i0) * 256 + e0;
            const f32x4 a0 = *(const GAS f32x4*)fk, a1 = *(const GAS f32x4*)(fk + 4), b0 = *(const GAS f32x4*)(fk + 256 + 128), b1 = *(const GAS f32x4*)(fk + 256 + 128 + 4);
            const f32x4 c0 = *(const GAS f32x4*)fv, c1 = *(const GAS f32x4*)(fv + 4), d0 = *(const GAS f32x4*)(fv + 256 + 128), d1 = *(const GAS f32x4*)(fv + 256 + 128 + 4);
            xk[0] += a0.x + b0.x; xk[1] += a0.y + b0.y; xk[2] += a0.z + b0.z; xk[3] += a0.w + b0.w; xk[4] += a1.x + b1.x; xk[5] += a1.y + b1.y; xk[6] += a1.z + b1.z; xk[7] += a1.w + b1.w;
            xv[0] += c0.x + d0.x; xv[1] += c0.y + d0.y; xv[2] += c0.z + d0.z; xv[3] += c0.w + d0.w; xv[4] += c1.x + d1.x; xv[5] += c1.y + d1.y; xv[6] += c1.z + d1.z; xv[7] += c1.w + d1.w; }
        unsigned kh[8], kl[8], vh[8], vl[8];
#pragma unroll
        for (int q = 0; q < 8; ++q) { const float hk = silu_f(xk[q]), hv = silu_f(xv[q]); kh[q] = f2bf(hk); kl[q] = f2bf(hk - bf2f(kh[q])); vh[q] = f2bf(hv); vl[q] = f2bf(hv - bf2f(vh[q])); }
        u32x4 w;
        w.x = kh[0] | (kh[1] << 16); w.y = kh[2] | (kh[3] << 16); w.z = kh[4] | (kh[5] << 16); w.w = kh[6] | (kh[7] << 16); hkh[kk] = __builtin_bit_cast(bf16x8, w);
        w.x = kl[0] | (kl[1] << 16); w.y = kl[2] | (kl[3] << 16); w.z = kl[4] | (kl[5] << 16); w.w = kl[6] | (kl[7] << 16); hkl[kk] = __builtin_bit_cast(bf16x8, w);
        w.x = vh[0] | (vh[1] << 16); w.y = vh[2] | (vh[3] << 16); w.z = vh[4] | (vh[5] << 16); w.w = vh[6] | (vh[7] << 16); hvh[kk] = __builtin_bit_cast(bf16x8, w);
        w.x = vl[0] | (vl[1] << 16); w.y = vl[2] | (vl[3] << 16); w.z = vl[4] | (vl[5] << 16); w.w = vl[6] | (vl[7] << 16); hvl[kk] = __builtin_bit_cast(bf16x8, w); if (NS > 1) asm volatile("" ::: "memory"); }
#pragma unroll
    for (int dt = 0; dt < 8; ++dt) { kc[dt] = (f32x4){0.f, 0.f, 0.f, 0.f}; vc[dt] = (f32x4){0.f, 0.f, 0.f, 0.f}; }
#pragma unroll
    for (int kk = 0; kk < 4; ++kk)
#pragma unroll
        for (int dt = 0; dt < 8; ++dt) { const LAS unsigned char* wp = lds + (16 * dt + j) * 272 + (4 * kk + c) * 16;
            const bf16x8 wkh = *(const LAS bf16x8*)wp, wkl = *(const LAS bf16x8*)(wp + CW_IMG), wvh = *(const LAS bf16x8*)(wp + 2 * CW_IMG), wvl = *(const LAS bf16x8*)(wp + 3 * CW_IMG);
            kc[dt] = __builtin_amdgcn_mfma_f32_16x16x32_bf16(wkl, hkh[kk], kc[dt], 0, 0, 0); kc[dt] = __builtin_amdgcn_mfma_f32_16x16x32_bf16(wkh, hkl[kk], kc[dt], 0, 0, 0); kc[dt] = __builtin_amdgcn_mfma_f32_16x16x32_bf16(wkh, hkh[kk], kc[dt], 0, 0, 0);
            vc[dt] = __builtin_amdgcn_mfma_f32_16x16x32_bf16(wvl, hvh[kk], vc[dt], 0, 0, 0); vc[dt] = __builtin_amdgcn_mfma_f32_16x16x32_bf16(wvh, hvl[kk], vc[dt], 0, 0, 0); vc[dt] = __builtin_amdgcn_mfma_f32_16x16x32_bf16(wvh, hvh[kk], vc[dt], 0, 0, 0);
            if (dt & 1) asm volatile("" ::: "memory"); }
    float ss = 0.f;
#pragma unroll
    for (int dt = 0; dt < 8; ++dt) ss += (kc[dt][0] * kc[dt][0] + kc[dt][1] * kc[dt][1]) + (kc[dt][2] * kc[dt][2] + kc[dt][3] * kc[dt][3]);
    ss += __shfl_xor(ss, 16); ss += __shfl_xor(ss, 32); const float rn = rsqrtf(ss * (1.0f / 128.0f) + EPS);
#pragma unroll
    for (int dt = 0; dt < 8; ++dt) { const f32x4 gn = *(const GAS f32x4*)(knorm0 + 16 * dt + 4 * c); kc[dt] = kc[dt] * rn * gn; }
    const float* rr = rope + (size_t)(16 * (i0 + j) + 31) * 32; const f32x4 cs = *(const GAS f32x4*)(rr + 4 * c), sn = *(const GAS f32x4*)(rr + 16 + 4 * c);
    const f32x4 x1 = kc[0], x2 = kc[1]; kc[0] = x1 * cs - x2 * sn; kc[1] = x2 * cs + x1 * sn;
}

constexpr float QSC = 0.08838834764831845f * 1.4426950408889634f;
struct FinRow { f32x2 ks[2], wv[4], qv[16]; };
__device__ __forceinline__ void finish_row_load(const Params& p, int m, int lane, FinRow& r) {
    const float* kvp = p.out + O_KVP + (size_t)m * 1024; const float* wf = p.WINF() + (size_t)m * 512;
#pragma unroll
    for (int x = 0; x < 2; ++x) r.ks[x] = *(const GAS f32x2*)(kvp + (4 + x) * 128 + 2 * lane);
#pragma unroll
    for (int x = 0; x < 4; ++x) r.wv[x] = *(const GAS f32x2*)(wf + x * 128 + 2 * lane);
#pragma unroll
    for (int h = 0; h < 16; ++h) r.qv[h] = *(const GAS f32x2*)(p.QRAW() + (size_t)m * 2048 + h * 128 + 2 * lane);
}
__device__ __forceinline__ void finish_row_prompt(const Params& p, int m, int lane, const FinRow& r) {
    const int b = m >> 12, t = m & 4095; const float* rr = p.ROPE() + (size_t)t * 32;
    float* kvp = p.out + O_KVP + (size_t)m * 1024; float* wf = p.WINF() + (size_t)m * 512;
#pragma unroll
    for (int g = 0; g < 2; ++g) {
        { float a = r.ks[g].x, c = r.ks[g].y; norm_rope2(a, c, p.k_norm() + 128, rr, lane, true);
          *(GAS f32x2*)(kvp + 512 + g * 128 + 2 * lane) = (f32x2){a, c};
          *(GAS unsigned*)(p.KSLC() + ((size_t)(b * 2 + g) * 4096 + t) * 128 + 2 * lane) = pk2(a, c); }
        { float a = r.wv[g].x, c = r.wv[g].y; norm_rope2(a, c, p.k_norm() + 256, rr, lane, true);
          *(GAS f32x2*)(wf + g * 128 + 2 * lane) = (f32x2){a, c};
          *(GAS unsigned*)(p.KWIN() + ((size_t)(b * 2 + g) * 4096 + t) * 128 + 2 * lane) = pk2(a, c);
          if (t >= 3584) { float* wo = p.out + O_WINP + ((size_t)b * 512 + (t - 3584)) * 512; *(GAS f32x2*)(wo + g * 128 + 2 * lane) = (f32x2){a, c}; *(GAS f32x2*)(wo + 256 + g * 128 + 2 * lane) = r.wv[2 + g]; } }
    }
#pragma unroll
    for (int h = 0; h < 16; ++h) { float a = r.qv[h].x, c = r.qv[h].y; norm_rope2(a, c, p.b_q_norm(), rr, lane, true); *(GAS unsigned*)(p.QN() + (size_t)m * 2048 + h * 128 + 2 * lane) = pk2(a * QSC, c * QSC); }
}
__device__ __forceinline__ void vt_item(const Params& p, int item, LAS unsigned char* lds) {
    const int tile = item & 63, g = (item >> 6) & 1, b = (item >> 7) & 1, which = item >> 8, tid = tid_opaque();
    LAS float* tl = (LAS float*)lds;
    const int m0 = b * 4096 + tile * 64;
    const float* src = which == 0 ? p.out + O_KVP + (size_t)m0 * 1024 + 768 + g * 128 : p.WINF() + (size_t)m0 * 512 + 256 + g * 128; const int ld = which == 0 ? 1024 : 512;
    f32x4 v[4];
#pragma unroll
    for (int k = 0; k < 4; ++k) { const int idx = tid + NT * k, tt = idx >> 5, d4 = (idx & 31) * 4; v[k] = *(const GAS f32x4*)(src + (size_t)tt * ld + d4); }
#pragma unroll
    for (int k = 0; k < 4; ++k) { const int idx = tid + NT * k, tt = idx >> 5, d4 = (idx & 31) * 4; LAS float* d = tl + tt * 129 + d4; d[0] = v[k].x; d[1] = v[k].y; d[2] = v[k].z; d[3] = v[k].w; }
    __syncthreads();
    bf16* dst = (which == 0 ? p.VSLCT() : p.VWINT()) + (size_t)((b * 2 + g) * 64 + tile) * 8192;
#pragma unroll
    for (int k = 0; k < 2; ++k) { const int idx = tid + NT * k, d = idx >> 3, ck = idx & 7; const LAS float* s = tl + (8 * ck) * 129 + d;
        u32x4 o; o.x = pk2(s[0], s[129]); o.y = pk2(s[2 * 129], s[3 * 129]); o.z = pk2(s[4 * 129], s[5 * 129]); o.w = pk2(s[6 * 129], s[7 * 129]);
        *(GAS u32x4*)(dst + d * 64 + 8 * ck) = o; }
    __syncthreads();
}
__device__ __forceinline__ void finish_row_sample(const Params& p, int i, int lane) {
    const float* src = p.KVQS() + (size_t)i * NKVQ; const float* rr = p.ROPE() + (size_t)8192 * 32;
    float* kvs = p.out + O_KVS + (size_t)i * 1024; float* wrow = p.out + O_WINS + ((size_t)i * 512 + 511) * 512;
    for (int ch = 0; ch < 28; ++ch) { f32x2 v = *(const GAS f32x2*)(src + ch * 128 + 2 * lane); float a = v.x, c = v.y;
        if (ch < 12) { const int s = ch >> 1, g = ch & 1;
            if (s == 2) norm_rope2(a, c, p.k_norm() + 128, rr, lane, true);
            if (s == 4) norm_rope2(a, c, p.k_norm() + 256, rr, lane, true);
            if (s < 4) *(GAS f32x2*)(kvs + s * 256 + g * 128 + 2 * lane) = (f32x2){a, c}; else *(GAS f32x2*)(wrow + (s - 4) * 256 + g * 128 + 2 * lane) = (f32x2){a, c}; }
        else { const int h = ch - 12; norm_rope2(a, c, p.b_q_norm(), rr, lane, true); *(GAS f32x2*)(p.QS() + (size_t)i * 2048 + h * 128 + 2 * lane) = (f32x2){a, c}; } }
    if (lane < 48) p.GS()[i * 48 + lane] = sigmoid_f(src[3584 + lane]);
}

#define MFMA16(a, b, c) __builtin_amdgcn_mfma_f32_16x16x32_bf16(a, b, c, 0, 0, 0)
__device__ __forceinline__ bf16x8 pack_p(const f32x4 a, const f32x4 b) { u32x4 w; w.x = pk2(a[0], a[1]); w.y = pk2(a[2], a[3]); w.z = pk2(b[0], b[1]); w.w = pk2(b[2], b[3]); return __builtin_bit_cast(bf16x8, w); }
constexpr int AT_KB = 0, AT_VB = 32768, AT_PS = 65536, AT_UM = 65536 + 16384;
#define AT_ISSUE(kt, vt, doV) do { stK0 = *(const GAS u32x4*)((kt) + gK); stK1 = *(const GAS u32x4*)((kt) + gK + 32 * 128); \
    if (doV) { stV0 = *(const GAS u32x4*)((vt) + gV); stV1 = *(const GAS u32x4*)((vt) + gV + 4096); } } while (0)
#define AT_COMMIT(buf, doV) do { *(LAS u32x4*)(lds + AT_KB + (buf) * 16384 + lK) = stK0; *(LAS u32x4*)(lds + AT_KB + (buf) * 16384 + lK + 8192) = stK1; \
    if (doV) { *(LAS u32x4*)(lds + AT_VB + (buf) * 16384 + lV) = stV0; *(LAS u32x4*)(lds + AT_VB + (buf) * 16384 + lV + 8192) = stV1; } } while (0)
constexpr float AT_SHIFT = 16.0f;
#define AT_SCORES(buf, blk0, FULL, rowok, tlo, thi) \
    f32x4 s4[2][2]; \
    _Pragma("unroll") for (int pp = 0; pp < 2; ++pp) { f32x4 a0_ = {0.f, 0.f, 0.f, 0.f}, a1_ = {0.f, 0.f, 0.f, 0.f};                   \
        _Pragma("unroll") for (int kk = 0; kk < 4; ++kk) { a0_ = MFMA16(*(const LAS bf16x8*)(lds + AT_KB + (buf) * 16384 + (2 * pp) * 4096 + kofs[kk]), qf[kk], a0_); \
            a1_ = MFMA16(*(const LAS bf16x8*)(lds + AT_KB + (buf) * 16384 + (2 * pp + 1) * 4096 + kofs[kk]), qf[kk], a1_); } \
        s4[pp][0] = a0_; s4[pp][1] = a1_; \
        if (pp == 0) asm volatile("" ::: "memory"); } \
    _Pragma("unroll") for (int pp = 0; pp < 2; ++pp) _Pragma("unroll") for (int hb = 0; hb < 2; ++hb) _Pragma("unroll") for (int e = 0; e < 4; ++e) { \
        if ((FULL) == 0) { const int kpos_ = (blk0) + 32 * pp + 8 * c + 4 * hb + e; const bool ok_ = (rowok) && kpos_ <= (thi) && kpos_ >= (tlo); s4[pp][hb][e] = ok_ ? s4[pp][hb][e] : -1e30f; } \
        if ((FULL) == 1) s4[pp][hb][e] = (rowok) ? s4[pp][hb][e] : -1e30f; }
#define AT_PV(buf) \
    _Pragma("unroll") for (int pp = 0; pp < 2; ++pp) { const bf16x8 pf_ = pack_p(s4[pp][0], s4[pp][1]); \
        _Pragma("unroll") for (int dt = 0; dt < 8; ++dt) oa[dt] = MFMA16(*(const LAS bf16x8*)(lds + AT_VB + (buf) * 16384 + dt * 2048 + vofs[pp]), pf_, oa[dt]); \
        if (pp == 0) asm volatile("" ::: "memory"); }
#define AT_STEP_ONLINE(buf, blk0, FULL, rowok, tlo, thi) do { AT_SCORES(buf, blk0, FULL, rowok, tlo, thi) \
    float ps_ = 0.f; \
    _Pragma("unroll") for (int pp = 0; pp < 2; ++pp) _Pragma("unroll") for (int hb = 0; hb < 2; ++hb) _Pragma("unroll") for (int e = 0; e < 4; ++e) { \
        const float pv_ = __builtin_amdgcn_exp2f(s4[pp][hb][e] - AT_SHIFT); s4[pp][hb][e] = pv_; ps_ += pv_; } \
    l_run += ps_; \
    AT_PV(buf) } while (0)
#define AT_STEP_STATS(buf, blk0, thi) do { AT_SCORES(buf, blk0, 0, true, 0, thi) \
    float ps_ = 0.f; \
    _Pragma("unroll") for (int pp = 0; pp < 2; ++pp) _Pragma("unroll") for (int hb = 0; hb < 2; ++hb) _Pragma("unroll") for (int e = 0; e < 4; ++e) ps_ += __builtin_amdgcn_exp2f(s4[pp][hb][e] - AT_SHIFT); \
    l_run += ps_; } while (0)
#define AT_STEP_FINAL(buf, blk0, thi) do { AT_SCORES(buf, blk0, 0, true, 0, thi) \
    _Pragma("unroll") for (int pp = 0; pp < 2; ++pp) _Pragma("unroll") for (int hb = 0; hb < 2; ++hb) { _Pragma("unroll") for (int e = 0; e < 4; ++e) { \
        s4[pp][hb][e] = __builtin_amdgcn_exp2f(s4[pp][hb][e] - AT_SHIFT) * il_c; } \
        f32x4 hs_ = s4[pp][hb]; \
        _Pragma("unroll") for (int e = 0; e < 4; ++e) { float x_ = hs_[e]; x_ += __shfl_xor(x_, 1); x_ += __shfl_xor(x_, 2); x_ += __shfl_xor(x_, 4); hs_[e] = x_; } \
        if (r == 0) *(LAS f32x4*)(ps + qi * 256 + (blk0) + 32 * pp + 8 * c + 4 * hb) = hs_; } \
    AT_PV(buf) } while (0)

__device__ __forceinline__ void attn_prompt_unit(const Params& p, int b, int g, int t0w, LAS unsigned char* lds, int tid) {
    const int wave = tid >> 6, lane = tid & 63;
    const int c = lane >> 4, j = lane & 15, qi = j >> 3, r = j & 7, h = g * 8 + r;
    const int t0 = t0w + 2 * wave, t = t0 + qi, m = b * 4096 + t, bg = b * 2 + g;
    LAS float* ps = (LAS float*)(lds + AT_PS + wave * 2048);
    unsigned kofs[4], vofs[2];
#pragma unroll
    for (int kk = 0; kk < 4; ++kk) kofs[kk] = (unsigned)(j * 256 + (((4 * kk + c) ^ j) * 16));
#pragma unroll
    for (int pp = 0; pp < 2; ++pp) vofs[pp] = (unsigned)(j * 128 + (((4 * pp + c) ^ ((j >> 1) & 7)) * 16));
    unsigned gK, lK, gV, lV;
    { const int rho = tid >> 4, q = tid & 15, i = rho & 15, t4 = rho >> 4; const int key = 32 * (t4 >> 1) + 4 * (t4 & 1) + 8 * (i >> 2) + (i & 3);
      gK = (unsigned)(key * 128 + q * 8); lK = (unsigned)(rho * 256 + ((q ^ i) * 16));
      const int d = tid >> 3, qv = tid & 7; gV = (unsigned)(d * 64 + qv * 8); lV = (unsigned)(d * 128 + ((qv ^ ((d >> 1) & 7)) * 16)); }
    u32x4 stK0, stK1, stV0, stV1;
    bf16x8 qf[4];
    { const GAS bf16* qp = (const GAS bf16*)p.QN() + (size_t)m * 2048 + h * 128 + 8 * c;
#pragma unroll
      for (int kk = 0; kk < 4; ++kk) qf[kk] = *(const GAS bf16x8*)(qp + 32 * kk); }
    f32x4 res[8]; f32x4 oa[8]; float l_run;
    int cb = 0;
    const GAS bf16* kbW = (const GAS bf16*)p.KWIN() + (size_t)(bg * 4096) * 128;
    const GAS bf16* vtbW = (const GAS bf16*)p.VWINT() + (size_t)(bg * 64) * 8192;
    const int w_lo = (t0w >= 511 ? t0w - 511 : 0) >> 6, w_hi = (t0w + 15) >> 6, w_nb = w_hi - w_lo + 1;
    {
        const GAS bf16* kc = (const GAS bf16*)p.KC() + (size_t)(bg * 256) * 128;
        const GAS bf16* vct = (const GAS bf16*)p.VCT() + (size_t)(bg * 4) * 8192;
        const int nvis = (t >= 31) ? ((t - 31) >> 4) + 1 : 0;
        const int tl = t0w + 15; const int nvis_wg = (tl >= 31) ? ((tl - 31) >> 4) + 1 : 0; const int nb = (nvis_wg + 63) >> 6;
        l_run = 0.f;
        if (nb > 0) { AT_ISSUE(kc, vct, false); AT_COMMIT(0, false); } else { AT_ISSUE(kbW + (size_t)w_lo * 8192, vtbW + (size_t)w_lo * 8192, true); AT_COMMIT(0, true); }
        __syncthreads();
        for (int n = 0; n < nb; ++n) {
            if (n + 1 < nb) AT_ISSUE(kc + (size_t)(n + 1) * 8192, vct, false); else AT_ISSUE(kc, vct, true);
            AT_STEP_STATS(cb, 64 * n, nvis - 1);
            if (n + 1 < nb) AT_COMMIT(cb ^ 1, false); else AT_COMMIT(cb ^ 1, true);
            __syncthreads(); cb ^= 1; }
        float lt = l_run; lt += __shfl_xor(lt, 16); lt += __shfl_xor(lt, 32); const float il_c = lt > 0.f ? 1.0f / lt : 0.f;
#pragma unroll
        for (int dt = 0; dt < 8; ++dt) oa[dt] = (f32x4){0.f, 0.f, 0.f, 0.f};
        if (lane < 64) { *(LAS f32x4*)(ps + 4 * lane) = (f32x4){0.f, 0.f, 0.f, 0.f}; *(LAS f32x4*)(ps + 256 + 4 * lane) = (f32x4){0.f, 0.f, 0.f, 0.f}; }
        for (int n = 0; n < nb; ++n) {
            if (n + 1 < nb) AT_ISSUE(kc + (size_t)(n + 1) * 8192, vct + (size_t)(n + 1) * 8192, true); else AT_ISSUE(kbW + (size_t)w_lo * 8192, vtbW + (size_t)w_lo * 8192, true);
            AT_STEP_FINAL(cb, 64 * n, nvis - 1);
            AT_COMMIT(cb ^ 1, true);
            __syncthreads(); cb ^= 1; }
        const float g_c = sigmoid_f(p.GATE()[(size_t)m * 256 + h * 3 + 0]);
#pragma unroll
        for (int dt = 0; dt < 8; ++dt) res[dt] = oa[dt] * g_c;
    }
    unsigned long long selm0, selm1;
    {
        unsigned long long sm[2];
#pragma unroll
        for (int q2 = 0; q2 < 2; ++q2) { const int tq = t0 + q2, s = lane, cur = tq >> 6; float a = 0.f;
#pragma unroll
            for (int dn = -1; dn <= 3; ++dn) { const int n = 4 * s + dn; if (n >= 0 && n < 255) a += ps[q2 * 256 + n]; }
            const bool causal = s <= cur, forced = (s == 0) || (s == cur) || (s == cur - 1);
            const float score = causal ? a + (forced ? 1e4f : 0.f) : -1e30f; int rank = 0;
#pragma unroll 8
            for (int s2 = 0; s2 < 64; ++s2) { const float v2 = __shfl(score, s2); rank += ((v2 > score) || (v2 == score && s2 < s)) ? 1 : 0; }
            sm[q2] = __ballot(rank < 16 && causal); }
        selm0 = sm[0]; selm1 = sm[1];
    }
    const unsigned long long myU = selm0 | selm1;
    if (lane == 0) *(LAS unsigned long long*)(lds + AT_UM + wave * 8) = myU;
    __syncthreads();
    unsigned long long U = 0ull;
#pragma unroll
    for (int w = 0; w < 8; ++w) U |= *(const LAS unsigned long long*)(lds + AT_UM + w * 8);
    U = __builtin_amdgcn_readfirstlane((unsigned)U) | ((unsigned long long)__builtin_amdgcn_readfirstlane((unsigned)(U >> 32)) << 32);
    const GAS bf16* kbS = (const GAS bf16*)p.KSLC() + (size_t)(bg * 4096) * 128;
    const GAS bf16* vtbS = (const GAS bf16*)p.VSLCT() + (size_t)(bg * 64) * 8192;
    {
#pragma unroll
        for (int dt = 0; dt < 8; ++dt) oa[dt] = (f32x4){0.f, 0.f, 0.f, 0.f};
        l_run = 0.f;
        const int s_first = __builtin_ctzll(U);
        for (int n = 0; n < w_nb; ++n) { const int s = w_lo + n;
            if (n + 1 < w_nb) AT_ISSUE(kbW + (size_t)(s + 1) * 8192, vtbW + (size_t)(s + 1) * 8192, true); else AT_ISSUE(kbS + (size_t)s_first * 8192, vtbS + (size_t)s_first * 8192, true);
            if (64 * s + 63 >= t0 - 511 && 64 * s <= t0 + 1) { if (64 * s >= t0 - 510 && 64 * s + 63 <= t0) AT_STEP_ONLINE(cb, 64 * s, 1, true, 0, 0); else AT_STEP_ONLINE(cb, 64 * s, 0, true, t - 511, t); }
            AT_COMMIT(cb ^ 1, true);
            __syncthreads(); cb ^= 1; }
        float lt = l_run; lt += __shfl_xor(lt, 16); lt += __shfl_xor(lt, 32); const float f = sigmoid_f(p.GATE()[(size_t)m * 256 + h * 3 + 2]) / lt;
#pragma unroll
        for (int dt = 0; dt < 8; ++dt) res[dt] += oa[dt] * f;
    }
    {
#pragma unroll
        for (int dt = 0; dt < 8; ++dt) oa[dt] = (f32x4){0.f, 0.f, 0.f, 0.f};
        l_run = 0.f;
        const unsigned long long mym = qi ? selm1 : selm0;
        int s = __builtin_ctzll(U); U &= U - 1;
        for (;;) { const bool more = U != 0ull; const int sn = more ? __builtin_ctzll(U) : 0; U &= U - 1;
            if (more) AT_ISSUE(kbS + (size_t)sn * 8192, vtbS + (size_t)sn * 8192, true);
            if ((myU >> s) & 1ull) { const bool rowsel = (mym >> s) & 1ull;
                if (64 * s + 63 <= t0) AT_STEP_ONLINE(cb, 64 * s, 1, rowsel, 0, 0); else AT_STEP_ONLINE(cb, 64 * s, 0, rowsel, 0, t); }
            if (more) AT_COMMIT(cb ^ 1, true);
            __syncthreads(); cb ^= 1;
            if (!more) break;
            s = sn; }
        float lt = l_run; lt += __shfl_xor(lt, 16); lt += __shfl_xor(lt, 32); const float f = sigmoid_f(p.GATE()[(size_t)m * 256 + h * 3 + 1]) / lt;
#pragma unroll
        for (int dt = 0; dt < 8; ++dt) res[dt] += oa[dt] * f;
    }
    bf16* op = p.OB() + (size_t)m * 2048 + h * 128 + 4 * c;
#pragma unroll
    for (int dt = 0; dt < 8; ++dt) { u32x2 w; w.x = pk2(res[dt][0], res[dt][1]); w.y = pk2(res[dt][2], res[dt][3]); *(GAS u32x2*)(op + 16 * dt) = w; }
}

template <int KIND> __device__ __forceinline__ void sample_attn(const Params& p, int item, LAS unsigned char* lds) {
    constexpr int NK = KIND == 2 ? 1024 : 512, KPW = NK / 8;
    const int b = item >> 1, g = item & 1, tid = tid_opaque(), wave = tid >> 6, lane = tid & 63;
    LAS float* Qf = (LAS float*)lds;
    LAS float* S = (LAS float*)(lds + 4096);
    LAS float* PT = (LAS float*)(lds + 4096 + 32768);
    LAS float* R = (LAS float*)(lds + 4096 + 65536);
    LAS float* IMP = (LAS float*)(lds + 4096 + 98304);
    LAS int* FLG = (LAS int*)(lds + 4096 + 98304 + 640);
    LAS int* SELL = (LAS int*)(lds + 4096 + 98304 + 1280);
    const float scale = 0.08838834764831845f;
    for (int idx = tid; idx < 1024; idx += NT) Qf[idx] = p.QS()[(size_t)b * 2048 + g * 1024 + idx];
    if (KIND == 2 && tid < 16) SELL[tid] = p.SELG()[item * 16 + tid];
    __syncthreads();
    const float* sbase0 = nullptr; const float* sbase1 = nullptr; bool snew0 = false, snew1 = false;
    if constexpr (KIND == 2) {
        const int sa = SELL[2 * wave], sb2 = SELL[2 * wave + 1]; snew0 = sa >= 128; snew1 = sb2 >= 128;
        const int pa = p.ptab()[b * NPAGE + (snew0 ? 0 : sa >> 1)], pb = p.ptab()[b * NPAGE + (snew1 ? 0 : sb2 >> 1)];
        sbase0 = snew0 ? p.out + O_KVS + (size_t)b * 1024 + 512 + g * 128 : p.cache() + ((size_t)pa * 128 + (sa & 1) * 64) * 1024 + 512 + g * 128;
        sbase1 = snew1 ? p.out + O_KVS + (size_t)b * 1024 + 512 + g * 128 : p.cache() + ((size_t)pb * 128 + (sb2 & 1) * 64) * 1024 + 512 + g * 128; }
    if constexpr (KIND == 0) {
        const int n = wave * 64 + lane; float sc[8];
#pragma unroll
        for (int hh = 0; hh < 8; ++hh) sc[hh] = 0.f;
        const GAS f32x4* kr = (const GAS f32x4*)(p.KCS() + ((size_t)(b * 2 + g) * 512 + (n < 511 ? n : 510)) * 128);
#pragma unroll 4
        for (int d4 = 0; d4 < 32; ++d4) { const f32x4 kv = kr[d4];
#pragma unroll
            for (int hh = 0; hh < 8; ++hh) { const f32x4 qv = *(const LAS f32x4*)(Qf + hh * 128 + 4 * d4); sc[hh] += (kv.x * qv.x + kv.y * qv.y) + (kv.z * qv.z + kv.w * qv.w); } }
#pragma unroll
        for (int hh = 0; hh < 8; ++hh) S[hh * NK + n] = n < 511 ? sc[hh] * scale : -1e30f;
    } else {
        const int c = lane >> 4, j = lane & 15;
        bf16x8 qf[4];
#pragma unroll
        for (int kk = 0; kk < 4; ++kk) { f32x4 a = {0.f, 0.f, 0.f, 0.f}, bq = {0.f, 0.f, 0.f, 0.f};
            if (j < 8) { a = *(const LAS f32x4*)(Qf + j * 128 + 32 * kk + 8 * c); bq = *(const LAS f32x4*)(Qf + j * 128 + 32 * kk + 8 * c + 4); }
            qf[kk] = pack_p(a, bq); }
        for (int tb = 0; tb < KPW / 16; tb += 4) {
            f32x4 x0[4][4], x1[4][4]; bool vld[4];
#pragma unroll
            for (int u = 0; u < 4; ++u) { const int tl = tb + u; const int slot = wave * KPW + tl * 16 + j; const float* kr; bool valid = true;
                if constexpr (KIND == 1) { kr = slot < 511 ? p.state() + ((size_t)b * 512 + slot + 1) * 512 + g * 128 : p.out + O_WINS + ((size_t)b * 512 + 511) * 512 + g * 128; }
                else { const int kq = slot & 63; const bool hi = (tl >= 4);
                    const float* bb = hi ? sbase1 : sbase0; const bool nw = hi ? snew1 : snew0; valid = !nw || kq == 0; kr = bb + (nw ? 0 : kq * 1024); }
                vld[u] = valid;
#pragma unroll
                for (int kk = 0; kk < 4; ++kk) { x0[u][kk] = *(const GAS f32x4*)(kr + 32 * kk + 8 * c); x1[u][kk] = *(const GAS f32x4*)(kr + 32 * kk + 8 * c + 4); } }
#pragma unroll
            for (int u = 0; u < 4; ++u) { const int tl = tb + u; f32x4 acc = {0.f, 0.f, 0.f, 0.f};
#pragma unroll
                for (int kk = 0; kk < 4; ++kk) acc = MFMA16(pack_p(x0[u][kk], x1[u][kk]), qf[kk], acc);
#pragma unroll
                for (int e = 0; e < 4; ++e) { const bool v = __shfl((int)vld[u], 4 * c + e) != 0; if (j < 8) S[j * NK + wave * KPW + tl * 16 + 4 * c + e] = v ? acc[e] * scale : -1e30f; } } }
    }
    __syncthreads();
    { float vals[NK / 64]; float mx = -1e30f;
#pragma unroll
      for (int k = 0; k < NK / 64; ++k) { vals[k] = S[wave * NK + lane + 64 * k]; mx = fmaxf(mx, vals[k]); }
      mx = wave_max(mx); float sum = 0.f;
#pragma unroll
      for (int k = 0; k < NK / 64; ++k) { vals[k] = vals[k] > -0.5e30f ? __expf(vals[k] - mx) : 0.f; sum += vals[k]; }
      sum = wave_sum(sum); const float inv = 1.0f / sum;
#pragma unroll
      for (int k = 0; k < NK / 64; ++k) PT[(lane + 64 * k) * 8 + wave] = vals[k] * inv; }
    __syncthreads();
    { float a0[8], a1[8];
#pragma unroll
      for (int hh = 0; hh < 8; ++hh) { a0[hh] = 0.f; a1[hh] = 0.f; }
      for (int kb = 0; kb < KPW; kb += 32) {
          f32x2 vv[32];
#pragma unroll
          for (int u = 0; u < 32; ++u) { const int kq = kb + u, slot = wave * KPW + kq; const float* vr;
              if constexpr (KIND == 0) vr = p.VCS() + ((size_t)(b * 2 + g) * 512 + (slot < 511 ? slot : 510)) * 128;
              else if constexpr (KIND == 1) vr = slot < 511 ? p.state() + ((size_t)b * 512 + slot + 1) * 512 + 256 + g * 128 : p.out + O_WINS + ((size_t)b * 512 + 511) * 512 + 256 + g * 128;
              else { const int k6 = slot & 63; const bool hi = kq >= 64; vr = (hi ? sbase1 : sbase0) + 256 + ((hi ? snew1 : snew0) ? 0 : k6 * 1024); }
              vv[u] = *(const GAS f32x2*)(vr + 2 * lane); }
#pragma unroll
          for (int u = 0; u < 32; ++u) { const int slot = wave * KPW + kb + u; const f32x2 v = vv[u]; const f32x4 p0 = *(const LAS f32x4*)(PT + slot * 8), p1 = *(const LAS f32x4*)(PT + slot * 8 + 4);
              a0[0] += p0.x * v.x; a1[0] += p0.x * v.y; a0[1] += p0.y * v.x; a1[1] += p0.y * v.y; a0[2] += p0.z * v.x; a1[2] += p0.z * v.y; a0[3] += p0.w * v.x; a1[3] += p0.w * v.y;
              a0[4] += p1.x * v.x; a1[4] += p1.x * v.y; a0[5] += p1.y * v.x; a1[5] += p1.y * v.y; a0[6] += p1.z * v.x; a1[6] += p1.z * v.y; a0[7] += p1.w * v.x; a1[7] += p1.w * v.y; } }
#pragma unroll
      for (int hh = 0; hh < 8; ++hh) *(LAS f32x2*)(R + (wave * 8 + hh) * 128 + 2 * lane) = (f32x2){a0[hh], a1[hh]}; }
    if constexpr (KIND == 0) {
        if (tid < 129) { const int s = tid; float a = 0.f;
            for (int dn = -1; dn <= 3; ++dn) { const int n = 4 * s + dn; if (n >= 0 && n < 511) { const f32x4 x = *(const LAS f32x4*)(PT + n * 8), y = *(const LAS f32x4*)(PT + n * 8 + 4); a += ((x.x + x.y) + (x.z + x.w)) + ((y.x + y.y) + (y.z + y.w)); } }
            IMP[s] = a + ((s == 0 || s >= 127) ? 1e4f : 0.f); }
    }
    __syncthreads();
    if constexpr (KIND == 0) {
        if (tid < 129) { const float v = IMP[tid]; int rank = 0; for (int s2 = 0; s2 < 129; ++s2) { const float v2 = IMP[s2]; rank += ((v2 > v) || (v2 == v && s2 < tid)) ? 1 : 0; } FLG[tid] = rank < 16 ? 1 : 0; }
    }
    { const int hh = tid >> 6, hq = g * 8 + hh; f32x2 o = {0.f, 0.f};
#pragma unroll
      for (int w = 0; w < 8; ++w) { const f32x2 x = *(const LAS f32x2*)(R + (w * 8 + hh) * 128 + 2 * lane); o.x += x.x; o.y += x.y; }
      const float gt = p.GS()[b * 48 + hq * 3 + (KIND == 0 ? 0 : KIND == 1 ? 2 : 1)]; const size_t oo = (size_t)b * 2048 + hq * 128 + 2 * lane;
      if constexpr (KIND == 0) *(GAS f32x2*)(p.OSFC() + oo) = o * gt;
      else if constexpr (KIND == 1) *(GAS f32x2*)(p.OSFW() + oo) = o * gt;
      else { const f32x2 oc = *(const GAS f32x2*)(p.OSFC() + oo), ow = *(const GAS f32x2*)(p.OSFW() + oo); *(GAS unsigned*)(p.OSB() + oo) = pk2(oc.x + ow.x + o.x * gt, oc.y + ow.y + o.y * gt); } }
    __syncthreads();
    if constexpr (KIND == 0) { if (tid < 129 && FLG[tid]) { int idx = 0; for (int s2 = 0; s2 < tid; ++s2) idx += FLG[s2]; if (idx < 16) p.SELG()[item * 16 + idx] = tid; } }
    __syncthreads();
}
#ifndef PROBE_MASK
#define PROBE_MASK 0
#endif

constexpr int NPHASE = 14;
template <int PH> __device__ __forceinline__ void run_phase(const Params& p, LAS unsigned char* lds) {
    const int tid = tid_opaque(), wave = tid >> 6, lane = tid & 63, G = gridDim.x; const int gw = blockIdx.x * 8 + wave, NGW = G * 8;
    if constexpr (PH == 0) { phase0(p, lds); }
    if constexpr (PH == 1) {
        if (blockIdx.x == 0 && tid < 256) { float a[32];
#pragma unroll
            for (int rr = 0; rr < 32; ++rr) a[rr] = p.CBIAS()[((tid >> 7) * 32 + rr) * 128 + (tid & 127)];
            float sacc = 0.f;
#pragma unroll
            for (int rr = 0; rr < 32; ++rr) sacc += a[rr];
            p.CBIASF()[tid] = sacc; }
        if ((blockIdx.x >> 2) & 1) cmp_stream_gemm(p, lds);
        { pg8::Gemm g{p.XB(), p.W_ain(), MP, 4096, 2048, 2048, 2048}; pg8::StaticOrder S; S.init(MP, 4096, G, (int)blockIdx.x); EpiA1 E{p.U(), p.V(), p.x_ssq(), p.v_ssq()};
          pg8::gemm_phase<EpiA1, pg8::StaticOrder, true, true>(lds, g, S, E); }
        if (!((blockIdx.x >> 2) & 1)) cmp_stream_gemm(p, lds);
        { SkEpi e{1, p.xs_ssq(), p.US(), p.VS(), nullptr, nullptr, nullptr}; skinny_gemm(lds, p.XSB(), 2048, p.W_ain(), 4096, e); }
    }
    if constexpr (PH == 2) {
        if constexpr ((PROBE_MASK >> 21) & 1) { cmp_stream_gemm(p, lds); __syncthreads(); }
        gating_block(p, lds);
        for (int i = gw; i < MS; i += NGW) sample_gating_row(p, i, lane);
        __syncthreads();
        cmp_w2_to_lds(p, lds); __syncthreads();
        for (int it = gw; it < 64 * 32; it += NGW) { const int bg = it >> 5, i0 = (it & 31) * 16; const size_t r0 = (size_t)bg * 512 + i0;
            f32x4 kc[8], vc[8]; cmp_finish16<1>(p.FCMPS() + r0 * 256, p.FCMPS() + (32768 + r0) * 256, 0, i0, 511, lds, p.k_norm(), p.ROPE(), lane, kc, vc);
            const int c = lane >> 4, j = lane & 15;
            if (i0 + j < 511) {
#pragma unroll
                for (int dt = 0; dt < 8; ++dt) { *(GAS f32x4*)(p.KCS() + (r0 + j) * 128 + 16 * dt + 4 * c) = kc[dt]; *(GAS f32x4*)(p.VCS() + (r0 + j) * 128 + 16 * dt + 4 * c) = vc[dt]; } } }
        __syncthreads();
    }
    if constexpr (PH == 3) {
        { pg8::Gemm g{p.GT(), p.W_aout(), MP, 2048, 2048, 2048, 2048}; pg8::StaticOrder S; S.init(MP, 2048, G, (int)blockIdx.x); EpiRes E{p.x_p(), p.H1(), p.H1B(), p.h1_ssq()};
          pg8::gemm_phase<EpiRes, pg8::StaticOrder, true, true>(lds, g, S, E); }
        { SkEpi e{2, nullptr, p.H1S(), nullptr, p.x_s(), p.H1SB(), p.h1s_ssq()}; skinny_gemm(lds, p.GTS(), 2048, p.W_aout(), 2048, e); }
    }
    if constexpr (PH == 4 || PH == 12) {
        const bool l1 = PH == 12;
        { pg8::Gemm g{l1 ? p.H3B() : p.H1B(), l1 ? p.W_up1() : p.W_up0(), MP, 8192, 2048, 2048, 2048}; pg8::StaticOrder S; S.init(MP, 8192, G, (int)blockIdx.x); EpiUp E{p.ACT(), 8192, l1 ? p.h3_ssq() : p.h1_ssq()};
          pg8::gemm_phase<EpiUp, pg8::StaticOrder, true, true>(lds, g, S, E); }
        { SkEpi e{3, l1 ? p.h3s_ssq() : p.h1s_ssq(), nullptr, nullptr, nullptr, p.ACTS(), nullptr}; skinny_gemm(lds, l1 ? p.H3SB() : p.H1SB(), 2048, l1 ? p.W_up1() : p.W_up0(), 8192, e); }
    }
    if constexpr (PH == 5) {
        { pg8::Gemm g{p.ACT(), p.W_dn0(), MP, 2048, 8192, 8192, 8192}; pg8::StaticOrder S; S.init(MP, 2048, G, (int)blockIdx.x); EpiRes E{p.H1(), p.H2(), p.H2B(), p.h2_ssq()};
          pg8::gemm_phase<EpiRes, pg8::StaticOrder, true, true>(lds, g, S, E); }
        { SkEpi e{2, nullptr, p.H2S(), nullptr, p.H1S(), p.H2SB(), p.h2s_ssq()}; skinny_gemm(lds, p.ACTS(), 8192, p.W_dn0(), 2048, e); }
    }
    if constexpr (PH == 6) {
        { pg8::Gemm g{p.H2B(), p.W_kvq(), MP, NKVQ, 2048, 2048, 2048}; pg8::StaticOrder S; S.init(MP, NKVQ, G, (int)blockIdx.x); EpiKvq E{p.out + O_KVP, p.WINF(), p.QRAW(), p.GATE(), p.h2_ssq(), p.ACMP()};
          pg8::gemm_phase<EpiKvq, pg8::StaticOrder, true, true>(lds, g, S, E); }
        { SkEpi e{0, p.h2s_ssq(), p.KVQS(), nullptr, nullptr, nullptr, nullptr}; skinny_gemm(lds, p.H2SB(), 2048, p.W_kvq(), NKVQ, e, G - 32); }
    }
    if constexpr (PH == 7) {
        unsigned* hand = p.bar() + 8192;
        if (blockIdx.x < 32) { const int ks = (int)blockIdx.x >> 3;
          pg8::Gemm g{p.ACMP() + ks * 512, p.W_cmp() + ks * 512, 2048, 512, 512, 2048, 2048}; pg8::DiagOrder S{8, 4, 8, (int)blockIdx.x & 7}; EpiPlain E{p.FCMP8() + (size_t)ks * 2048 * 256};
          pg8::gemm_phase<EpiPlain, pg8::DiagOrder, true, true>(lds, g, S, E);
          VM_WAIT(); __syncthreads();
          if (tid == 0) { __builtin_amdgcn_fence(__ATOMIC_RELEASE, "agent"); asm volatile("s_waitcnt vmcnt(0)" ::: "memory"); __hip_atomic_fetch_add(hand + 64 * 64, 1u, __ATOMIC_RELAXED, __HIP_MEMORY_SCOPE_AGENT); } }
        { FinRow ra, rb; int m = gw;
          if (m < MP) finish_row_load(p, m, lane, ra);
          while (m < MP) { const int m1 = m + NGW; if (m1 < MP) finish_row_load(p, m1, lane, rb);
              finish_row_prompt(p, m, lane, ra);
              if (m1 >= MP) break;
              const int m2 = m1 + NGW; if (m2 < MP) finish_row_load(p, m2, lane, ra);
              finish_row_prompt(p, m1, lane, rb);
              m = m2; } }
        for (int it = blockIdx.x; it < 512; it += G) vt_item(p, it, lds);
        __syncthreads();
        if (blockIdx.x < 32) {
          if (blockIdx.x < 8) {
            if (tid < 64) { unsigned spins = 0; while (__builtin_amdgcn_readfirstlane(__hip_atomic_load(hand + 64 * 64, __ATOMIC_RELAXED, __HIP_MEMORY_SCOPE_AGENT)) < 32u && ++spins < (1u << 20)) __builtin_amdgcn_s_sleep(2);
                __builtin_amdgcn_fence(__ATOMIC_ACQUIRE, "agent"); asm volatile("s_waitcnt vmcnt(0)" ::: "memory"); }
            __syncthreads();
        cmp_w2_to_lds(p, lds);
        if (blockIdx.x < 8) {
            const size_t R0 = (size_t)blockIdx.x * 128;
            for (int half = 0; half < 2; ++half) for (int o0 = 0; o0 < 129 * 64; o0 += NT * 8) { f32x4 acc4[8];
#pragma unroll
                for (int k = 0; k < 8; ++k) { const int o = o0 + tid + NT * k; acc4[k] = (f32x4){0.f, 0.f, 0.f, 0.f};
                    if (o < 129 * 64 && R0 + (o >> 6) < 1024) { const float* src = p.FCMP8() + ((size_t)half * 1024 + R0 + (o >> 6)) * 256 + (o & 63) * 4;
                        acc4[k] = (*(const GAS f32x4*)src + *(const GAS f32x4*)(src + (size_t)2048 * 256)) + (*(const GAS f32x4*)(src + (size_t)2 * 2048 * 256) + *(const GAS f32x4*)(src + (size_t)3 * 2048 * 256)); } }
#pragma unroll
                for (int k = 0; k < 8; ++k) { const int o = o0 + tid + NT * k; if (o < 129 * 64 && R0 + (o >> 6) < 1024) *(GAS f32x4*)(p.FCMP() + ((size_t)half * 1024 + R0 + (o >> 6)) * 256 + (o & 63) * 4) = acc4[k]; } }
            VM_WAIT(); }
        __syncthreads();
        for (int it = gw; it < 4 * 16; it += NGW) { const int bg = it >> 4, i0 = (it & 15) * 16; const size_t r0 = (size_t)bg * 256 + i0;
            f32x4 kc[8], vc[8]; cmp_finish16<1>(p.FCMP() + r0 * 256, p.FCMP() + (1024 + r0) * 256, 0, i0, 255, lds, p.k_norm(), p.ROPE(), lane, kc, vc);
            const int c = lane >> 4, j = lane & 15, i = i0 + j; const bool ok = i < 255;
#pragma unroll
            for (int dt = 0; dt < 8; ++dt) { const f32x4 kk4 = ok ? kc[dt] : (f32x4){0.f, 0.f, 0.f, 0.f}, vv4 = ok ? vc[dt] : (f32x4){0.f, 0.f, 0.f, 0.f};
                u32x2 w; w.x = pk2(kk4[0], kk4[1]); w.y = pk2(kk4[2], kk4[3]); *(GAS u32x2*)(p.KC() + (r0 + j) * 128 + 16 * dt + 4 * c) = w;
                bf16* vt = p.VCT() + ((size_t)(bg * 4 + (i >> 6)) * 128 + 16 * dt + 4 * c) * 64 + (i & 63);
                vt[0] = (bf16)f2bf(vv4[0]); vt[64] = (bf16)f2bf(vv4[1]); vt[128] = (bf16)f2bf(vv4[2]); vt[192] = (bf16)f2bf(vv4[3]); } }
        __syncthreads();
          }
        } else if (blockIdx.x < 160) { const bool isw = blockIdx.x >= 96; const int item = (int)blockIdx.x - (isw ? 96 : 32);
            if (tid < 64) finish_row_sample(p, item >> 1, lane);
            VM_WAIT(); __syncthreads();
            if (!isw) {
                sample_attn<0>(p, item, lds);
                VM_WAIT(); __syncthreads();
                if (tid < 64) { unsigned* flag = hand + item * 64; unsigned spins = 0;
                    while (__builtin_amdgcn_readfirstlane(__hip_atomic_load(flag, __ATOMIC_RELAXED, __HIP_MEMORY_SCOPE_AGENT)) == 0u && ++spins < (1u << 20)) __builtin_amdgcn_s_sleep(2);
                    __builtin_amdgcn_fence(__ATOMIC_ACQUIRE, "agent"); asm volatile("s_waitcnt vmcnt(0)" ::: "memory"); }
                __syncthreads();
                sample_attn<2>(p, item, lds);
            } else {
                sample_attn<1>(p, item, lds);
                VM_WAIT(); __syncthreads();
                if (tid == 0) { __builtin_amdgcn_fence(__ATOMIC_RELEASE, "agent"); asm volatile("s_waitcnt vmcnt(0)" ::: "memory"); __hip_atomic_store(hand + item * 64, 1u, __ATOMIC_RELAXED, __HIP_MEMORY_SCOPE_AGENT); }
                late_weights(p, lds, 0, 2 * (G - 160) + item, 2 * (G - 160) + 64); late_weights(p, lds, 1, 2 * (G - 160) + item, 2 * (G - 160) + 64); }
        } else { const int k = (int)blockIdx.x - 160, nv = 2 * (G - 160) + 64;
            late_weights(p, lds, 0, 2 * k, nv); late_weights(p, lds, 0, 2 * k + 1, nv); late_weights(p, lds, 1, 2 * k, nv); late_weights(p, lds, 1, 2 * k + 1, nv); }
    }
    if constexpr (PH == 10) {
        for (int bi = blockIdx.x; bi < 1024; bi += G) { const int tile = bi >> 2, bg = bi & 3; attn_prompt_unit(p, bg >> 1, bg & 1, tile * 16, lds, tid); }
    }
    if constexpr (PH == 11) {
        { pg8::Gemm g{p.OB(), p.W_bout(), MP, 2048, 2048, 2048, 2048}; pg8::StaticOrder S; S.init(MP, 2048, G, (int)blockIdx.x); EpiRes E{p.H2(), p.H3(), p.H3B(), p.h3_ssq()};
          pg8::gemm_phase<EpiRes, pg8::StaticOrder, true, true>(lds, g, S, E); }
        { SkEpi e{2, nullptr, p.H3S(), nullptr, p.H2S(), p.H3SB(), p.h3s_ssq()}; skinny_gemm(lds, p.OSB(), 2048, p.W_bout(), 2048, e); }
    }
    if constexpr (PH == 13) {
        { pg8::Gemm g{p.ACT(), p.W_dn1(), MP, 2048, 8192, 8192, 8192}; pg8::StaticOrder S; S.init(MP, 2048, G, (int)blockIdx.x); EpiRes E{p.H3(), p.out + O_YP, nullptr, nullptr};
          pg8::gemm_phase<EpiRes, pg8::StaticOrder, true, true>(lds, g, S, E); }
        { SkEpi e{2, nullptr, p.out + O_YS, nullptr, p.H3S(), nullptr, nullptr}; skinny_gemm(lds, p.ACTS(), 8192, p.W_dn1(), 2048, e); }
    }
}

#ifndef MK_N_LAUNCHES
#define MK_N_LAUNCHES 1
#endif
#if MK_N_LAUNCHES != 1
template <int PH> __global__ void __launch_bounds__(NT, 2) k_phase(Params p) {
    extern __shared__ __attribute__((aligned(16))) unsigned char lds_raw[];
    run_phase<PH>(p, (LAS unsigned char*)lds_raw);
}
template <int PH> static void launch_phase(const Params& p, int grid, hipStream_t stream) {
    static bool attr = false;
    if (!attr) { (void)hipFuncSetAttribute((const void*)k_phase<PH>, hipFuncAttributeMaxDynamicSharedMemorySize, LDS_BYTES); attr = true; }
    hipLaunchKernelGGL(k_phase<PH>, dim3(grid), dim3(NT), LDS_BYTES, stream, p);
}
template <int PH> static void launch_all(const Params& p, int grid, hipStream_t stream) {
    launch_phase<PH>(p, grid, stream);
    if constexpr (PH + 1 < NPHASE) launch_all<PH + 1>(p, grid, stream);
}
#else
#define GRID_BAR() do { XcdBarrier b_; b_.bar = p.bar(); b_.x = xb_xcc_id(); b_.st = (volatile LAS unsigned*)(lds + MISC_OFF); xcd_barrier(b_); } while (0)
#define RUNP(k) do { run_phase<k>(p, lds); if constexpr ((PROBE_MASK >> k) & 1) { GRID_BAR(); run_phase<k>(p, lds); } } while (0)
__global__ void __launch_bounds__(NT, 2) k_mega(Params p) {
    extern __shared__ __attribute__((aligned(16))) unsigned char lds_raw[];
    LAS unsigned char* lds = (LAS unsigned char*)lds_raw;
    if (threadIdx.x < 4) ((LAS unsigned*)(lds + MISC_OFF))[threadIdx.x] = 0u;
    __syncthreads();
    (void)xcd_barrier_post(p.bar(), (volatile LAS unsigned*)(lds + MISC_OFF));
    RUNP(0); GRID_BAR();
    RUNP(1); GRID_BAR();
    RUNP(2); GRID_BAR();
    RUNP(3); GRID_BAR();
    RUNP(4); GRID_BAR();
    RUNP(5); GRID_BAR();
    RUNP(6); GRID_BAR();
    RUNP(7); GRID_BAR();
    RUNP(10); GRID_BAR();
    RUNP(11); GRID_BAR();
    RUNP(12); GRID_BAR();
    RUNP(13);
}
#endif

extern "C" void kernel_launch(void* const* d_in, const int* in_sizes, int n_in, void* d_out, int out_size, void* d_ws, size_t ws_size, hipStream_t stream) {
    (void)in_sizes; (void)n_in; (void)out_size; (void)ws_size;
    Params p{};
    for (int i = 0; i < 24; ++i) p.in[i] = d_in[i];
    p.out = (float*)d_out; p.ws = (unsigned char*)d_ws;
    static int grid = 0;
    if (grid == 0) { int dev = 0, cus = 0; if (hipGetDevice(&dev) != hipSuccess || hipDeviceGetAttribute(&cus, hipDeviceAttributeMultiprocessorCount, dev) != hipSuccess || cus <= 0) cus = 256; grid = cus; }
#if MK_N_LAUNCHES != 1
    launch_all<0>(p, grid, stream);
#else
    static bool attr = false;
    if (!attr) { (void)hipFuncSetAttribute((const void*)k_mega, hipFuncAttributeMaxDynamicSharedMemorySize, LDS_BYTES); attr = true; }
    (void)hipMemsetAsync(d_ws, 0, 65536, stream);
    hipLaunchKernelGGL(k_mega, dim3(grid), dim3(NT), LDS_BYTES, stream, p);
#endif
}
```

Before: 2.217 ms.

## Tile down-proj operands, bf16 residuals/q, split-K skinny down GEMM, reorder attention tiles

Several independent changes land together. The squared-ReLU activations and the down-projection weights are stored in 64-column K-tiles, and the GEMM gets per-operand K strides to read them. Residual epilogues now read a bf16 base and skip fp32 writes, the raw q buffer becomes bf16, and the epilogues use a permuted B layout for 16-byte stores. The decode down-projection becomes a 4-way split-K with atomic-counter reduction, and the prompt attention tile order is reversed for half the tiles to balance load. Reading residuals in bf16 adds rounding error, and the split-K path adds synchronisation and partial-sum traffic.

```diff
diff --git a/kernel.hip b/kernel.hip
--- a/kernel.hip
+++ b/kernel.hip
@@ -119,7 +119,7 @@
 __host__ __device__ __forceinline__ int perm32(int rho) { const int n = rho >> 4, i = rho & 15; return 8 * (i >> 2) + 4 * n + (i & 3); }
 
 struct Unit { int pm, pn; };
-struct Gemm { const bf16_t* A; const bf16_t* Bt; int M, N, K, lda, ldb; };
+struct Gemm { const bf16_t* A; const bf16_t* Bt; int M, N, K, lda, ldb; size_t ksa, ksb; };
 
 struct StaticOrder {
     int nM, nN, nwg, G, c;
@@ -159,6 +159,7 @@
     for (int i = 0; i < 2; ++i) { int R, C; stage_rc(tid * 16 + i * 8192, R, C); const int Rb = Epi::PERM ? ((R & ~31) + perm32(R & 31)) : R;
         voffA[i] = (unsigned)(R * g.lda + C) * 2u; voffB[i] = (unsigned)(Rb * g.ldb + C) * 2u; }
     const size_t kstep = (size_t)(BK * 2);
+    const size_t kstepA = g.ksa ? g.ksa : kstep, kstepB = g.ksb ? g.ksb : kstep;
     const size_t hstepA = (size_t)HALF * g.lda * 2, hstepB = (size_t)HALF * g.ldb * 2;
     const size_t tstepA = 2 * hstepA, tstepB = 2 * hstepB;
     const unsigned ldsw = (unsigned)wid * 1024u;
@@ -186,13 +187,13 @@
         PG8_STAGE(PG8_SB(0, 0), cB, voffB); PG8_STAGE(PG8_SB(0, 1), cB + hstepB, voffB); PG8_STAGE(PG8_SA(0, 0), cA, voffA); PG8_STAGE(PG8_SA(0, 1), cA + hstepA, voffA);
         if (wr == 1) PG8_BAR;
         PG8_WAIT_V(2); PG8_BAR;
-        PG8_STAGE(PG8_SB(1, 0), cB + kstep, voffB); PG8_STAGE(PG8_SA(1, 0), cA + kstep, voffA); PG8_STAGE(PG8_SB(1, 1), cB + hstepB + kstep, voffB);
+        PG8_STAGE(PG8_SB(1, 0), cB + kstepB, voffB); PG8_STAGE(PG8_SA(1, 0), cA + kstepA, voffA); PG8_STAGE(PG8_SB(1, 1), cB + hstepB + kstepB, voffB);
         PG8_WAIT_V(6); PG8_BAR;
     } else {
         PG8_STAGE(PG8_SB(0, 0), cB, voffB); PG8_STAGE(PG8_SA(0, 0), cA, voffA); PG8_STAGE(PG8_SB(0, 1), cB + hstepB, voffB); PG8_STAGE(PG8_SA(0, 1), cA + hstepA, voffA);
         if (wr == 1) PG8_BAR;
         PG8_WAIT_V(4); PG8_BAR;
-        PG8_STAGE(PG8_SB(1, 0), cB + kstep, voffB); PG8_STAGE(PG8_SA(1, 0), cA + kstep, voffA); PG8_STAGE(PG8_SB(1, 1), cB + hstepB + kstep, voffB);
+        PG8_STAGE(PG8_SB(1, 0), cB + kstepB, voffB); PG8_STAGE(PG8_SA(1, 0), cA + kstepA, voffA); PG8_STAGE(PG8_SB(1, 1), cB + hstepB + kstepB, voffB);
         PG8_WAIT_V(6); PG8_BAR;
     }
     for (;;) {
@@ -200,9 +201,9 @@
         const char* nA = has_next ? (const char*)g.A + (size_t)nxt.pm * tstepA : cA; const char* nB = has_next ? (const char*)g.Bt + (size_t)nxt.pn * tstepB : cB;
         for (int t = 0; t < nt; t += 2) {
             const bool last = (t == nt - 2);
-            const char* a1 = cA + (size_t)(t + 1) * kstep;
-            const char* a2 = last ? nA : cA + (size_t)(t + 2) * kstep; const char* b2 = last ? nB : cB + (size_t)(t + 2) * kstep;
-            const char* a3 = a2 + kstep; const char* b3 = b2 + kstep;
+            const char* a1 = cA + (size_t)(t + 1) * kstepA;
+            const char* a2 = last ? nA : cA + (size_t)(t + 2) * kstepA; const char* b2 = last ? nB : cB + (size_t)(t + 2) * kstepB;
+            const char* a3 = a2 + kstepA; const char* b3 = b2 + kstepB;
             if (last && has_next) S.a_ready(nxt);
             if constexpr (SP2) {
             PG8_LDB(B0, 0, 0); PG8_LDB(B1, 0, 1); PG8_SCHED; PG8_LDA(At, 0, 0); PG8_STAGE(PG8_SA(1, 1), a1 + hstepA, voffA);
@@ -316,7 +317,7 @@
     __device__ __forceinline__ float* H2() const { return (float*)(ws + 986251264ull); }
     __device__ __forceinline__ float* h2_ssq() const { return (float*)(ws + 1053360128ull); }
     __device__ __forceinline__ float* WINF() const { return (float*)(ws + 1054408704ull); }
-    __device__ __forceinline__ float* QRAW() const { return (float*)(ws + 1071185920ull); }
+    __device__ __forceinline__ bf16* QRAW() const { return (bf16*)(ws + 1071185920ull); }
     __device__ __forceinline__ float* GATE() const { return (float*)(ws + 1138294784ull); }
     __device__ __forceinline__ float* H3() const { return (float*)(ws + 1146683392ull); }
     __device__ __forceinline__ float* h3_ssq() const { return (float*)(ws + 1213792256ull); }
@@ -408,48 +409,49 @@
         for (int ai = 0; ai < 2; ++ai)
 #pragma unroll
             for (int m = 0; m < 4; ++m) { const int row = row0 + ai * 128 + m * 16; const float rs = row_rs(ssq_in, row, fq);
-                bf16* rowp = O + (size_t)row * ldc + colt;
+                bf16* rowp = ldc > 0 ? O + (size_t)row * ldc + colt : O + ((size_t)(colt >> 6) * (size_t)(-ldc) + row) * 64 + (colt & 63);
+                const size_t bjs = ldc > 0 ? (size_t)128 : (size_t)(-ldc) * 128;
 #pragma unroll
                 for (int bj = 0; bj < 2; ++bj) { f32x4 v0 = acc[ai][bj][m][0] * rs, v1 = acc[ai][bj][m][1] * rs;
 #pragma unroll
                     for (int j = 0; j < 4; ++j) { const float a = fmaxf(v0[j], 0.f), b = fmaxf(v1[j], 0.f); v0[j] = a * a; v1[j] = b * b; }
                     u32x4 w; w.x = pk2(v0[0], v0[1]); w.y = pk2(v0[2], v0[3]); w.z = pk2(v1[0], v1[1]); w.w = pk2(v1[2], v1[3]);
-                    *(GAS u32x4*)(rowp + bj * 128) = w; } }
+                    *(GAS u32x4*)(rowp + bj * bjs) = w; } }
     }
 };
 struct EpiRes {
-    static constexpr bool PERM = false;
-    const float* base; float* out; bf16* ob; float* ssq;
+    static constexpr bool PERM = true;
+    const float* base; const bf16* baseb; float* out; bf16* ob; float* ssq;
     __device__ __forceinline__ void init(f32x4 (&acc)[2][2][4][2], const pg8::Unit& u, int wr, int wc, int fr, int fq) const {
-        const int row0 = u.pm * 256 + wr * 64 + fr, col0 = u.pn * 256 + wc * 32 + 4 * fq;
+        const int row0 = u.pm * 256 + wr * 64 + fr, col0 = u.pn * 256 + wc * 32 + 8 * fq;
 #pragma unroll
         for (int ai = 0; ai < 2; ++ai)
 #pragma unroll
             for (int m = 0; m < 4; ++m) { const size_t off = (size_t)(row0 + ai * 128 + m * 16) * 2048 + col0;
 #pragma unroll
-                for (int bj = 0; bj < 2; ++bj)
-#pragma unroll
-                    for (int n = 0; n < 2; ++n) acc[ai][bj][m][n] = *(const GAS f32x4*)(base + off + bj * 128 + n * 16); } }
+                for (int bj = 0; bj < 2; ++bj) {
+                    if (baseb) { const u32x4 w = *(const GAS u32x4*)(baseb + off + bj * 128);
+                        acc[ai][bj][m][0] = (f32x4){__uint_as_float(w.x << 16), __uint_as_float(w.x & 0xffff0000u), __uint_as_float(w.y << 16), __uint_as_float(w.y & 0xffff0000u)};
+                        acc[ai][bj][m][1] = (f32x4){__uint_as_float(w.z << 16), __uint_as_float(w.z & 0xffff0000u), __uint_as_float(w.w << 16), __uint_as_float(w.w & 0xffff0000u)}; }
+                    else { acc[ai][bj][m][0] = *(const GAS f32x4*)(base + off + bj * 128); acc[ai][bj][m][1] = *(const GAS f32x4*)(base + off + bj * 128 + 4); } } } }
     __device__ __forceinline__ void operator()(const f32x4 (&acc)[2][2][4][2], const pg8::Unit& u, int wr, int wc, int fr, int fq) const {
-        const int row0 = u.pm * 256 + wr * 64 + fr, col0 = u.pn * 256 + wc * 32 + 4 * fq;
+        const int row0 = u.pm * 256 + wr * 64 + fr, col0 = u.pn * 256 + wc * 32 + 8 * fq;
 #pragma unroll
         for (int ai = 0; ai < 2; ++ai)
 #pragma unroll
             for (int m = 0; m < 4; ++m) { const int row = row0 + ai * 128 + m * 16; const size_t off = (size_t)row * 2048 + col0; float q = 0.f;
 #pragma unroll
-                for (int bj = 0; bj < 2; ++bj)
-#pragma unroll
-                    for (int n = 0; n < 2; ++n) { const f32x4 o = acc[ai][bj][m][n];
-                        *(GAS f32x4*)(out + off + bj * 128 + n * 16) = o;
-                        if (ob) { u32x2 w; w.x = pk2(o[0], o[1]); w.y = pk2(o[2], o[3]); *(GAS u32x2*)(ob + off + bj * 128 + n * 16) = w; }
-                        q += (o[0] * o[0] + o[1] * o[1]) + (o[2] * o[2] + o[3] * o[3]); }
+                for (int bj = 0; bj < 2; ++bj) { const f32x4 o0 = acc[ai][bj][m][0], o1 = acc[ai][bj][m][1];
+                    if (out) { *(GAS f32x4*)(out + off + bj * 128) = o0; *(GAS f32x4*)(out + off + bj * 128 + 4) = o1; }
+                    if (ob) { u32x4 w; w.x = pk2(o0[0], o0[1]); w.y = pk2(o0[2], o0[3]); w.z = pk2(o1[0], o1[1]); w.w = pk2(o1[2], o1[3]); *(GAS u32x4*)(ob + off + bj * 128) = w; }
+                    q += ((o0[0] * o0[0] + o0[1] * o0[1]) + (o0[2] * o0[2] + o0[3] * o0[3])) + ((o1[0] * o1[0] + o1[1] * o1[1]) + (o1[2] * o1[2] + o1[3] * o1[3])); }
                 q += __shfl_xor(q, 16); q += __shfl_xor(q, 32);
                 if (ssq && fq == 0) ssq[(size_t)row * 32 + u.pn * 4 + wc] = q; }
     }
 };
 struct EpiKvq {
-    static constexpr bool PERM = false;
-    float *kvp, *winf, *qraw, *gate; const float* ssq_in; bf16* acmp;
+    static constexpr bool PERM = true;
+    float *kvp, *winf; bf16* qraw; float* gate; const float* ssq_in; bf16* acmp;
     __device__ __forceinline__ void init(f32x4 (&acc)[2][2][4][2], const pg8::Unit&, int, int, int, int) const {
 #pragma unroll
         for (int a = 0; a < 2; ++a)
@@ -462,19 +464,21 @@
     __device__ __forceinline__ void operator()(const f32x4 (&acc)[2][2][4][2], const pg8::Unit& u, int wr, int wc, int fr, int fq) const {
         float* base; int ld, c0;
         if (u.pn < 4) { base = kvp; ld = 1024; c0 = u.pn * 256; } else if (u.pn < 6) { base = winf; ld = 512; c0 = (u.pn - 4) * 256; }
-        else if (u.pn < 14) { base = qraw; ld = 2048; c0 = (u.pn - 6) * 256; } else { base = gate; ld = 256; c0 = 0; }
-        const int row0 = u.pm * 256 + wr * 64 + fr, col0 = c0 + wc * 32 + 4 * fq;
+        else if (u.pn < 14) { base = nullptr; ld = 2048; c0 = (u.pn - 6) * 256; } else { base = gate; ld = 256; c0 = 0; }
+        const bool isq = u.pn >= 6 && u.pn < 14;
+        const int row0 = u.pm * 256 + wr * 64 + fr, col0 = c0 + wc * 32 + 8 * fq;
 #pragma unroll
         for (int ai = 0; ai < 2; ++ai)
 #pragma unroll
             for (int m = 0; m < 4; ++m) { const int row = row0 + ai * 128 + m * 16; const float rs = row_rs(ssq_in, row, fq); float* rowp = base + (size_t)row * ld + col0;
 #pragma unroll
-                for (int bj = 0; bj < 2; ++bj)
-#pragma unroll
-                    for (int n = 0; n < 2; ++n) { const f32x4 v = acc[ai][bj][m][n] * rs; *(GAS f32x4*)(rowp + bj * 128 + n * 16) = v;
-                        if (u.pn < 2) {
-                            const int b = row >> 12, t = row & 4095; u32x2 w; w.x = pk2(v[0], v[1]); w.y = pk2(v[2], v[3]);
-                            *(GAS u32x2*)(acmp + ((size_t)(u.pn * 1024 + (b * 2 + bj) * 256 + (t >> 4))) * 2048 + (t & 15) * 128 + wc * 32 + n * 16 + 4 * fq) = w; } } }
+                for (int bj = 0; bj < 2; ++bj) { const f32x4 v0 = acc[ai][bj][m][0] * rs, v1 = acc[ai][bj][m][1] * rs;
+                    u32x4 w; w.x = pk2(v0[0], v0[1]); w.y = pk2(v0[2], v0[3]); w.z = pk2(v1[0], v1[1]); w.w = pk2(v1[2], v1[3]);
+                    if (isq) *(GAS u32x4*)(qraw + (size_t)row * 2048 + col0 + bj * 128) = w;
+                    else { *(GAS f32x4*)(rowp + bj * 128) = v0; *(GAS f32x4*)(rowp + bj * 128 + 4) = v1; }
+                    if (u.pn < 2) {
+                        const int b = row >> 12, t = row & 4095;
+                        *(GAS u32x4*)(acmp + ((size_t)(u.pn * 1024 + (b * 2 + bj) * 256 + (t >> 4))) * 2048 + (t & 15) * 128 + wc * 32 + 8 * fq) = w; } } }
     }
 };
 struct EpiPlain {
@@ -503,6 +507,7 @@
 };
 
 struct SkEpi { int mode; const float* ssq_in; float* f0; float* f1; const float* base; bf16* b0; float* ssq_out; };
+template <bool BTILED = false>
 __device__ __forceinline__ void skinny_gemm(LAS unsigned char* lds, const bf16* A, int K, const bf16* Bt, int N, const SkEpi e, int first = 0) {
     const int tid = tid_opaque(), wave = tid >> 6, lane = tid & 63, G = (int)gridDim.x - first, bx = (int)blockIdx.x - first;
     if (bx < 0 || bx >= N / 32) return;
@@ -518,13 +523,15 @@
         const int n0 = u * 32;
         const GAS bf16* ap = (const GAS bf16*)A + (size_t)r * K + wave * kw + h * 32;
         const GAS bf16* bp = (const GAS bf16*)Bt + (size_t)(n0 + r) * K + wave * kw + h * 32;
+        const GAS bf16* bpt = (const GAS bf16*)Bt + ((size_t)((wave * kw) >> 6) * N + n0 + r) * 64 + h * 32;
         f32x16 acc;
 #pragma unroll
         for (int i = 0; i < 16; ++i) acc[i] = 0.f;
         for (int k = 0; k < kw; k += 256) {
             bf16x8 a[16], b[16];
 #pragma unroll
-            for (int j = 0; j < 16; ++j) { a[j] = *(const GAS bf16x8*)(ap + k + 64 * (j >> 2) + 8 * (j & 3)); b[j] = *(const GAS bf16x8*)(bp + k + 64 * (j >> 2) + 8 * (j & 3)); }
+            for (int j = 0; j < 16; ++j) { a[j] = *(const GAS bf16x8*)(ap + k + 64 * (j >> 2) + 8 * (j & 3));
+                if constexpr (BTILED) b[j] = *(const GAS bf16x8*)(bpt + (size_t)((k >> 6) + (j >> 2)) * N * 64 + 8 * (j & 3)); else b[j] = *(const GAS bf16x8*)(bp + k + 64 * (j >> 2) + 8 * (j & 3)); }
 #pragma unroll
             for (int j = 0; j < 16; ++j) acc = __builtin_amdgcn_mfma_f32_32x32x16_bf16(a[j], b[j], acc, 0, 0, 0);
         }
@@ -547,6 +554,50 @@
     }
 }
 
+__device__ __forceinline__ void skinny_gemm_k4(LAS unsigned char* lds, const bf16* A, const bf16* Bt, const SkEpi e, float* part, unsigned* cnt) {
+    constexpr int K = 8192, N = 2048;
+    const int tid = tid_opaque(), wave = tid >> 6, lane = tid & 63, G = (int)gridDim.x;
+    LAS float* red = (LAS float*)lds;
+    LAS unsigned* flag = (LAS unsigned*)(lds + 8 * 32 * 33 * 4 + 256);
+    const int r = lane & 31, h = lane >> 5;
+    for (int w = blockIdx.x; w < 256; w += G) {
+        const int u = w >> 2, kq = w & 3, n0 = u * 32, kbase = kq * 2048 + wave * 256;
+        const GAS bf16* ap = (const GAS bf16*)A + (size_t)r * K + kbase + h * 32;
+        const GAS bf16* bpt = (const GAS bf16*)Bt + ((size_t)(kbase >> 6) * N + n0 + r) * 64 + h * 32;
+        f32x16 acc;
+#pragma unroll
+        for (int q = 0; q < 16; ++q) acc[q] = 0.f;
+        { bf16x8 a[16], b[16];
+#pragma unroll
+          for (int j = 0; j < 16; ++j) { a[j] = *(const GAS bf16x8*)(ap + 64 * (j >> 2) + 8 * (j & 3)); b[j] = *(const GAS bf16x8*)(bpt + (size_t)(j >> 2) * N * 64 + 8 * (j & 3)); }
+#pragma unroll
+          for (int j = 0; j < 16; ++j) acc = __builtin_amdgcn_mfma_f32_32x32x16_bf16(a[j], b[j], acc, 0, 0, 0); }
+#pragma unroll
+        for (int q = 0; q < 16; ++q) red[wave * (32 * 33) + ((q & 3) + 8 * (q >> 2) + 4 * h) * 33 + r] = acc[q];
+        __syncthreads();
+        const int j = tid & 31, i0 = tid >> 5;
+#pragma unroll
+        for (int ii = 0; ii < 2; ++ii) { const int i = i0 + 16 * ii; float v = 0.f;
+#pragma unroll
+            for (int ww = 0; ww < 8; ++ww) v += red[ww * (32 * 33) + i * 33 + j];
+            part[((size_t)kq * 32 + i) * N + n0 + j] = v; }
+        VM_WAIT(); __syncthreads();
+        if (tid == 0) { __builtin_amdgcn_fence(__ATOMIC_RELEASE, "agent"); asm volatile("s_waitcnt vmcnt(0)" ::: "memory");
+            *flag = __hip_atomic_fetch_add(cnt + u, 1u, __ATOMIC_RELAXED, __HIP_MEMORY_SCOPE_AGENT); }
+        __syncthreads();
+        if (*flag == 3u) {
+            if (tid < 64) { __builtin_amdgcn_fence(__ATOMIC_ACQUIRE, "agent"); asm volatile("s_waitcnt vmcnt(0)" ::: "memory"); }
+            __syncthreads();
+#pragma unroll
+            for (int ii = 0; ii < 2; ++ii) { const int i = i0 + 16 * ii; const float* pp = part + (size_t)i * N + n0 + j;
+                const float v = (pp[0] + pp[(size_t)32 * N]) + (pp[(size_t)64 * N] + pp[(size_t)96 * N]);
+                const int col = n0 + j; const float o = e.base[(size_t)i * N + col] + v; e.f0[(size_t)i * N + col] = o; if (e.b0) e.b0[(size_t)i * N + col] = (bf16)f2bf(o);
+                if (e.ssq_out) { float q = o * o; q += __shfl_xor(q, 1); q += __shfl_xor(q, 2); q += __shfl_xor(q, 4); q += __shfl_xor(q, 8); q += __shfl_xor(q, 16);
+                    if (j == 0) e.ssq_out[i * 64 + u] = q; } } }
+        __syncthreads();
+    }
+}
+
 __device__ __forceinline__ void norm_rope2(float& a, float& b, const float* gain, const float* rope_row, int lane, bool do_rope) {
     const float ss = wave_sum(a * a + b * b); const float r = rsqrtf(ss * (1.0f / 128.0f) + EPS);
     a = a * r * gain[2 * lane]; b = b * r * gain[2 * lane + 1];
@@ -557,6 +608,7 @@
     }
 }
 
+template <int tiledN = 0>
 __device__ __forceinline__ void transpose_item(const float* W, const float* gain, int K, int Nv, int ldw, bf16* WT, int row_off, int nblk, LAS float* scr, int item, int lane) {
     const int kb = item / nblk, nb = item % nblk, k0 = 64 * kb, n0 = 64 * nb; const int nn = n0 + 4 * (lane & 15), kq = lane >> 4;
     f32x4 v[16];
@@ -569,7 +621,8 @@
 #pragma unroll
     for (int jj = 0; jj < 8; ++jj) { const int id = lane + 64 * jj, n = id >> 3, ck = id & 7; const LAS float* s = scr + (8 * ck) * 65 + n;
         u32x4 o; o.x = pk2(s[0 * 65], s[1 * 65]); o.y = pk2(s[2 * 65], s[3 * 65]); o.z = pk2(s[4 * 65], s[5 * 65]); o.w = pk2(s[6 * 65], s[7 * 65]);
-        *(GAS u32x4*)(WT + (size_t)(row_off + n0 + n) * K + k0 + 8 * ck) = o; }
+        if constexpr (tiledN != 0) *(GAS u32x4*)(WT + ((size_t)kb * tiledN + row_off + n0 + n) * 64 + 8 * ck) = o;
+        else *(GAS u32x4*)(WT + (size_t)(row_off + n0 + n) * K + k0 + 8 * ck) = o; }
     LDS_WAIT(); asm volatile("" ::: "memory");
 }
 __device__ __forceinline__ void row_to_bf16_ssq(const float* xrow, bf16* orow, float* slots, int nslots, int lane) {
@@ -589,7 +642,7 @@
 #define TR(W_, g_, WT_, K_, Nv_, ldw_, roff_, nblk_) { const int cnt = ((K_) / 64) * (nblk_); if (r < cnt) { transpose_item(W_, g_, K_, Nv_, ldw_, WT_, roff_, nblk_, scr, r, lane); continue; } r -= cnt; }
         if (part == 0) { TR(p.b_w_out(), nullptr, p.W_bout(), 2048, 2048, 2048, 0, 32)
                          TR(p.mlp_w_up() + (size_t)2048 * 8192, p.mlp_norm() + 2048, p.W_up1(), 2048, 8192, 8192, 0, 128) }
-        else { TR(p.mlp_w_down() + (size_t)8192 * 2048, nullptr, p.W_dn1(), 8192, 2048, 2048, 0, 32) }
+        else { if (r < 128 * 32) { transpose_item<2048>(p.mlp_w_down() + (size_t)8192 * 2048, nullptr, 8192, 2048, 2048, p.W_dn1(), 0, 32, scr, r, lane); continue; } }
 #undef TR
     }
 }
@@ -599,7 +652,7 @@
 #pragma unroll
     for (int k = 0; k < 8; ++k) { const int id = tid + NT * k, n = id >> 4, q = id & 15; sg[k] = (unsigned)(n * 2048 + q * 8); sl[k] = (unsigned)(n * 256 + ((q ^ (n & 15)) * 16)); }
     for (int bp = blockIdx.x; bp < 512; bp += G) {
-        const int cc = (bp >> 1) & 1, g = bp & 1, rem = bp >> 2, b = rem >> 2, q8 = rem & 3;
+        const int cc = bp >> 8, rem = bp & 255, b = rem >> 3, g = (rem >> 2) & 1, q8 = rem & 3;
         const int n0 = (q8 * 8 + wave) * 16, pos0 = 16 * (n0 + i); const int page = p.ptab()[b * NPAGE + (pos0 >> 7)];
         const float* arow = p.cache() + ((size_t)page * 128 + (pos0 & 127)) * 1024 + cc * 256 + g * 128 + 8 * c4;
         const bf16* wsrc = p.W_cmp() + (size_t)cc * 256 * 2048;
@@ -649,7 +702,7 @@
         TR(p.a_w_in(), p.a_norm(), p.W_ain(), 2048, 4096, 4096, 0, 64)
         TR(p.a_w_out(), nullptr, p.W_aout(), 2048, 2048, 2048, 0, 32)
         TR(p.mlp_w_up(), p.mlp_norm(), p.W_up0(), 2048, 8192, 8192, 0, 128)
-        TR(p.mlp_w_down(), nullptr, p.W_dn0(), 8192, 2048, 2048, 0, 32)
+        { const int cnt = 128 * 32; if (r < cnt) { transpose_item<2048>(p.mlp_w_down(), nullptr, 8192, 2048, 2048, p.W_dn0(), 0, 32, scr, r, lane); continue; } r -= cnt; }
         TR(p.w_kv(), p.kv_norm(), p.W_kvq(), 2048, 1536, 1536, 0, 24)
         TR(p.b_w_in(), p.b_norm(), p.W_kvq(), 2048, 2096, 2096, 1536, 36)
         TR(p.cmp_w1(), nullptr, p.W_cmp(), 2048, 128, 128, 0, 2)
@@ -792,7 +845,7 @@
 }
 
 constexpr float QSC = 0.08838834764831845f * 1.4426950408889634f;
-struct FinRow { f32x2 ks[2], wv[4], qv[16]; };
+struct FinRow { f32x2 ks[2], wv[4]; unsigned qw[16]; };
 __device__ __forceinline__ void finish_row_load(const Params& p, int m, int lane, FinRow& r) {
     const float* kvp = p.out + O_KVP + (size_t)m * 1024; const float* wf = p.WINF() + (size_t)m * 512;
 #pragma unroll
@@ -800,7 +853,7 @@
 #pragma unroll
     for (int x = 0; x < 4; ++x) r.wv[x] = *(const GAS f32x2*)(wf + x * 128 + 2 * lane);
 #pragma unroll
-    for (int h = 0; h < 16; ++h) r.qv[h] = *(const GAS f32x2*)(p.QRAW() + (size_t)m * 2048 + h * 128 + 2 * lane);
+    for (int h = 0; h < 16; ++h) r.qw[h] = *(const GAS unsigned*)(p.QRAW() + (size_t)m * 2048 + h * 128 + 2 * lane);
 }
 __device__ __forceinline__ void finish_row_prompt(const Params& p, int m, int lane, const FinRow& r) {
     const int b = m >> 12, t = m & 4095; const float* rr = p.ROPE() + (size_t)t * 32;
@@ -816,7 +869,7 @@
           if (t >= 3584) { float* wo = p.out + O_WINP + ((size_t)b * 512 + (t - 3584)) * 512; *(GAS f32x2*)(wo + g * 128 + 2 * lane) = (f32x2){a, c}; *(GAS f32x2*)(wo + 256 + g * 128 + 2 * lane) = r.wv[2 + g]; } }
     }
 #pragma unroll
-    for (int h = 0; h < 16; ++h) { float a = r.qv[h].x, c = r.qv[h].y; norm_rope2(a, c, p.b_q_norm(), rr, lane, true); *(GAS unsigned*)(p.QN() + (size_t)m * 2048 + h * 128 + 2 * lane) = pk2(a * QSC, c * QSC); }
+    for (int h = 0; h < 16; ++h) { float a = bf2f(r.qw[h] & 0xffffu), c = __builtin_bit_cast(float, r.qw[h] & 0xffff0000u); norm_rope2(a, c, p.b_q_norm(), rr, lane, true); *(GAS unsigned*)(p.QN() + (size_t)m * 2048 + h * 128 + 2 * lane) = pk2(a * QSC, c * QSC); }
 }
 __device__ __forceinline__ void vt_item(const Params& p, int item, LAS unsigned char* lds) {
     const int tile = item & 63, g = (item >> 6) & 1, b = (item >> 7) & 1, which = item >> 8, tid = tid_opaque();
@@ -1117,10 +1170,10 @@
 #pragma unroll
             for (int rr = 0; rr < 32; ++rr) sacc += a[rr];
             p.CBIASF()[tid] = sacc; }
-        if ((blockIdx.x >> 2) & 1) cmp_stream_gemm(p, lds);
+        if (blockIdx.x & 1) cmp_stream_gemm(p, lds);
         { pg8::Gemm g{p.XB(), p.W_ain(), MP, 4096, 2048, 2048, 2048}; pg8::StaticOrder S; S.init(MP, 4096, G, (int)blockIdx.x); EpiA1 E{p.U(), p.V(), p.x_ssq(), p.v_ssq()};
           pg8::gemm_phase<EpiA1, pg8::StaticOrder, true, true>(lds, g, S, E); }
-        if (!((blockIdx.x >> 2) & 1)) cmp_stream_gemm(p, lds);
+        if (!(blockIdx.x & 1)) cmp_stream_gemm(p, lds);
         { SkEpi e{1, p.xs_ssq(), p.US(), p.VS(), nullptr, nullptr, nullptr}; skinny_gemm(lds, p.XSB(), 2048, p.W_ain(), 4096, e); }
     }
     if constexpr (PH == 2) {
@@ -1138,20 +1191,20 @@
         __syncthreads();
     }
     if constexpr (PH == 3) {
-        { pg8::Gemm g{p.GT(), p.W_aout(), MP, 2048, 2048, 2048, 2048}; pg8::StaticOrder S; S.init(MP, 2048, G, (int)blockIdx.x); EpiRes E{p.x_p(), p.H1(), p.H1B(), p.h1_ssq()};
+        { pg8::Gemm g{p.GT(), p.W_aout(), MP, 2048, 2048, 2048, 2048}; pg8::StaticOrder S; S.init(MP, 2048, G, (int)blockIdx.x); EpiRes E{nullptr, p.XB(), nullptr, p.H1B(), p.h1_ssq()};
           pg8::gemm_phase<EpiRes, pg8::StaticOrder, true, true>(lds, g, S, E); }
         { SkEpi e{2, nullptr, p.H1S(), nullptr, p.x_s(), p.H1SB(), p.h1s_ssq()}; skinny_gemm(lds, p.GTS(), 2048, p.W_aout(), 2048, e); }
     }
     if constexpr (PH == 4 || PH == 12) {
         const bool l1 = PH == 12;
-        { pg8::Gemm g{l1 ? p.H3B() : p.H1B(), l1 ? p.W_up1() : p.W_up0(), MP, 8192, 2048, 2048, 2048}; pg8::StaticOrder S; S.init(MP, 8192, G, (int)blockIdx.x); EpiUp E{p.ACT(), 8192, l1 ? p.h3_ssq() : p.h1_ssq()};
+        { pg8::Gemm g{l1 ? p.H3B() : p.H1B(), l1 ? p.W_up1() : p.W_up0(), MP, 8192, 2048, 2048, 2048}; pg8::StaticOrder S; S.init(MP, 8192, G, (int)blockIdx.x); EpiUp E{p.ACT(), -MP, l1 ? p.h3_ssq() : p.h1_ssq()};
           pg8::gemm_phase<EpiUp, pg8::StaticOrder, true, true>(lds, g, S, E); }
         { SkEpi e{3, l1 ? p.h3s_ssq() : p.h1s_ssq(), nullptr, nullptr, nullptr, p.ACTS(), nullptr}; skinny_gemm(lds, l1 ? p.H3SB() : p.H1SB(), 2048, l1 ? p.W_up1() : p.W_up0(), 8192, e); }
     }
     if constexpr (PH == 5) {
-        { pg8::Gemm g{p.ACT(), p.W_dn0(), MP, 2048, 8192, 8192, 8192}; pg8::StaticOrder S; S.init(MP, 2048, G, (int)blockIdx.x); EpiRes E{p.H1(), p.H2(), p.H2B(), p.h2_ssq()};
+        { pg8::Gemm g{p.ACT(), p.W_dn0(), MP, 2048, 8192, 64, 64, (size_t)MP * 128, (size_t)2048 * 128}; pg8::StaticOrder S; S.init(MP, 2048, G, (int)blockIdx.x); EpiRes E{nullptr, p.H1B(), nullptr, p.H2B(), p.h2_ssq()};
           pg8::gemm_phase<EpiRes, pg8::StaticOrder, true, true>(lds, g, S, E); }
-        { SkEpi e{2, nullptr, p.H2S(), nullptr, p.H1S(), p.H2SB(), p.h2s_ssq()}; skinny_gemm(lds, p.ACTS(), 8192, p.W_dn0(), 2048, e); }
+        { SkEpi e{2, nullptr, p.H2S(), nullptr, p.H1S(), p.H2SB(), p.h2s_ssq()}; skinny_gemm_k4(lds, p.ACTS(), p.W_dn0(), e, p.H1(), p.bar() + 8192 + 64 * 64 + 64); }
     }
     if constexpr (PH == 6) {
         { pg8::Gemm g{p.H2B(), p.W_kvq(), MP, NKVQ, 2048, 2048, 2048}; pg8::StaticOrder S; S.init(MP, NKVQ, G, (int)blockIdx.x); EpiKvq E{p.out + O_KVP, p.WINF(), p.QRAW(), p.GATE(), p.h2_ssq(), p.ACMP()};
@@ -1222,17 +1275,18 @@
             late_weights(p, lds, 0, 2 * k, nv); late_weights(p, lds, 0, 2 * k + 1, nv); late_weights(p, lds, 1, 2 * k, nv); late_weights(p, lds, 1, 2 * k + 1, nv); }
     }
     if constexpr (PH == 10) {
-        for (int bi = blockIdx.x; bi < 1024; bi += G) { const int tile = bi >> 2, bg = bi & 3; attn_prompt_unit(p, bg >> 1, bg & 1, tile * 16, lds, tid); }
+        for (int bi = blockIdx.x; bi < 1024; bi += G) { int tile = bi >> 2; const int bg = bi & 3; if (tile & 64) tile ^= 63;
+            attn_prompt_unit(p, bg >> 1, bg & 1, tile * 16, lds, tid); }
     }
     if constexpr (PH == 11) {
-        { pg8::Gemm g{p.OB(), p.W_bout(), MP, 2048, 2048, 2048, 2048}; pg8::StaticOrder S; S.init(MP, 2048, G, (int)blockIdx.x); EpiRes E{p.H2(), p.H3(), p.H3B(), p.h3_ssq()};
+        { pg8::Gemm g{p.OB(), p.W_bout(), MP, 2048, 2048, 2048, 2048}; pg8::StaticOrder S; S.init(MP, 2048, G, (int)blockIdx.x); EpiRes E{nullptr, p.H2B(), nullptr, p.H3B(), p.h3_ssq()};
           pg8::gemm_phase<EpiRes, pg8::StaticOrder, true, true>(lds, g, S, E); }
         { SkEpi e{2, nullptr, p.H3S(), nullptr, p.H2S(), p.H3SB(), p.h3s_ssq()}; skinny_gemm(lds, p.OSB(), 2048, p.W_bout(), 2048, e); }
     }
     if constexpr (PH == 13) {
-        { pg8::Gemm g{p.ACT(), p.W_dn1(), MP, 2048, 8192, 8192, 8192}; pg8::StaticOrder S; S.init(MP, 2048, G, (int)blockIdx.x); EpiRes E{p.H3(), p.out + O_YP, nullptr, nullptr};
+        { pg8::Gemm g{p.ACT(), p.W_dn1(), MP, 2048, 8192, 64, 64, (size_t)MP * 128, (size_t)2048 * 128}; pg8::StaticOrder S; S.init(MP, 2048, G, (int)blockIdx.x); EpiRes E{nullptr, p.H3B(), p.out + O_YP, nullptr, nullptr};
           pg8::gemm_phase<EpiRes, pg8::StaticOrder, true, true>(lds, g, S, E); }
-        { SkEpi e{2, nullptr, p.out + O_YS, nullptr, p.H3S(), nullptr, nullptr}; skinny_gemm(lds, p.ACTS(), 8192, p.W_dn1(), 2048, e); }
+        { SkEpi e{2, nullptr, p.out + O_YS, nullptr, p.H3S(), nullptr, nullptr}; skinny_gemm_k4(lds, p.ACTS(), p.W_dn1(), e, p.H1() + (size_t)4 * 32 * 2048, p.bar() + 8192 + 64 * 64 + 128); }
     }
 }
 
@@ -1254,7 +1308,7 @@
     if constexpr (PH + 1 < NPHASE) launch_all<PH + 1>(p, grid, stream);
 }
 #else
-#define GRID_BAR() do { XcdBarrier b_; b_.bar = p.bar(); b_.x = xb_xcc_id(); b_.st = (volatile LAS unsigned*)(lds + MISC_OFF); xcd_barrier(b_); } while (0)
+#define GRID_BAR() do { XcdBarrier b_; b_.bar = p.bar(); b_.x = xb_xcc_id(); b_.st = (volatile LAS unsigned*)(lds + MISC_OFF); xcd_barrier(b_); if constexpr ((PROBE_MASK >> 23) & 1) xcd_barrier(b_); } while (0)
 #define RUNP(k) do { run_phase<k>(p, lds); if constexpr ((PROBE_MASK >> k) & 1) { GRID_BAR(); run_phase<k>(p, lds); } } while (0)
 __global__ void __launch_bounds__(NT, 2) k_mega(Params p) {
     extern __shared__ __attribute__((aligned(16))) unsigned char lds_raw[];
```

Result: faster. 2.042 ms (-7.9%).
